# Optimization experiments

Hardware: AMD Instinct MI355X
Metric: run time of the kernel (lower is better)

The kernel has to match this reference:

```python
"""One inference step of a bidirectional hybrid diffusion / flow-matching trunk (DEPTH layers), run for
(i) a context pass over new requests and (ii) a denoising step over noisy latent tokens, with shared weights.

Layer l (sandwich RMSNorm, adaLN shift/scale/gate from SiLU(cond) @ w_mod[l]):
  even l: one combined input projection -> [bidirectional chunked GLA heads | windowed GQA heads with sink]
          -> concatenated -> one output projection
  odd  l: multi-head latent attention (low-rank q / kv, decoupled 2-D rotary key)
  every l: squared-ReLU MLP (hidden 4*D_MODEL)
Context tokens are modulated by c_ctx and read only context tokens; latent tokens read all context tokens
(and, for GLA, start each direction's scan from that direction's final context state).

Inputs:
  x_prompt       (BATCH, SEQ, D_MODEL)
  x_sample       (DEC_BATCH, DEC_SEQ, D_MODEL)
  state_gla_fwd  (DEC_BATCH, N_AB, H_A, DK_A, DV_A)   final forward context scan state per even layer
  state_gla_bwd  (DEC_BATCH, N_AB, H_A, DK_A, DV_A)   final backward context scan state per even layer
  cache_swa_k    (DEC_BATCH, N_AB, PAST_LEN, KV_B, D_B) context keys of windowed GQA (no rotary)
  cache_swa_v    (DEC_BATCH, N_AB, PAST_LEN, KV_B, D_B) context values of windowed GQA
  cache_mla_ckv  (DEC_BATCH, N_C, PAST_LEN, KV_LORA)  normalised compressed context kv latent per odd layer
  cache_mla_kr   (DEC_BATCH, N_C, PAST_LEN, ROPE_C)   decoupled context key (no rotary) per odd layer
  c              (DEC_BATCH, D_MODEL), c_ctx (D_MODEL,), then weights.
Output tuple:
  (y_prompt (BATCH, SEQ, D_MODEL), y_sample (DEC_BATCH, DEC_SEQ, D_MODEL),
   new_state_gla_fwd (BATCH, N_AB, H_A, DK_A, DV_A), new_state_gla_bwd (BATCH, N_AB, H_A, DK_A, DV_A),
   new_cache_swa_k (BATCH, N_AB, SEQ, KV_B, D_B), new_cache_swa_v (BATCH, N_AB, SEQ, KV_B, D_B),
   new_cache_mla_ckv (BATCH, N_C, SEQ, KV_LORA), new_cache_mla_kr (BATCH, N_C, SEQ, ROPE_C))
"""
import jax
import jax.numpy as jnp
from jax import lax

D_MODEL = 1024
BATCH = 16
SEQ = 256
DEPTH = 4
DEC_BATCH = 2
DEC_SEQ = 1024
PAST_LEN = 512

GRID_W = 64
N_AB = (DEPTH + 1) // 2
N_C = DEPTH // 2
D_FF = 4 * D_MODEL
EPS = 1e-6
ROPE_BASE = 10000.0
Q_BLOCK = 128
H_A = 4
DK_A = D_MODEL // 16
DV_A = D_MODEL // 8
GK_RANK = 16
GATE_NORM = 16.0
GLA_CHUNK = 64
H_B = 8
KV_B = 2
G_B = H_B // KV_B
D_B = 64
WINDOW = 128
WIN_BLOCK = 128
AB_SPLITS = (H_A * DK_A, H_A * DK_A, H_A * DV_A, H_A * DV_A, 2 * GK_RANK, H_B * D_B, KV_B * D_B, KV_B * D_B)
AB_IN = 2 * H_A * DK_A + 2 * H_A * DV_A + 2 * GK_RANK + H_B * D_B + 2 * KV_B * D_B
MIX_AB = H_A * DV_A + H_B * D_B
H_C = 16
NOPE_C = 64
ROPE_C = 32
V_C = 64
Q_LORA = 384
KV_LORA = 256
DOWN_C = Q_LORA + KV_LORA + ROPE_C


def rmsnorm(x, g):
    xf = x.astype(jnp.float32)
    y = xf * lax.rsqrt(jnp.mean(xf * xf, axis=-1, keepdims=True) + EPS)
    return (y * g.astype(jnp.float32)).astype(x.dtype)


def split_last(x, sizes):
    out, o = [], 0
    for s in sizes:
        out.append(x[..., o:o + s])
        o += s
    return out


def rope_2d(x, rows, cols):
    hd = x.shape[-1]
    nf = hd // 4
    inv = ROPE_BASE ** (-jnp.arange(nf, dtype=jnp.float32) / nf)
    ang = jnp.stack([rows[:, None] * inv, cols[:, None] * inv], axis=1)
    ang = ang.reshape((ang.shape[0],) + (1,) * (x.ndim - 3) + (2, nf))
    cos, sin = jnp.cos(ang), jnp.sin(ang)
    xr = x.astype(jnp.float32).reshape(x.shape[:-1] + (2, 2, nf))
    x1, x2 = xr[..., 0, :], xr[..., 1, :]
    out = jnp.stack([x1 * cos - x2 * sin, x1 * sin + x2 * cos], axis=-2)
    return out.reshape(x.shape).astype(x.dtype)


def adaln(cvec, w_mod, b_mod):
    m = jax.nn.silu(cvec) @ w_mod + b_mod
    m = m.reshape(cvec.shape[0], 1, 6, D_MODEL)
    return [m[:, :, i] for i in range(6)]


def pre(x, g, shift, scale):
    return rmsnorm(x, g) * (1 + scale) + shift


def post(x, out, g, gate):
    return x + gate * rmsnorm(out, g)


def sq_relu_mlp(h, w1, w2):
    return jnp.square(jax.nn.relu(h @ w1)) @ w2


def gla_chunked(q, k, v, g, s0):
    B, L, H, _ = q.shape
    dv = v.shape[-1]
    nc = L // GLA_CHUNK

    def chunks(a):
        return a.astype(jnp.float32).reshape(B, nc, GLA_CHUNK, H, a.shape[-1]).transpose(1, 0, 3, 2, 4)

    causal = jnp.tril(jnp.ones((GLA_CHUNK, GLA_CHUNK), dtype=bool))

    def step(s, inp):
        qc, kc, vc, gc = inp
        b = jnp.cumsum(gc, axis=2)
        o_inter = jnp.einsum('bhtd,bhde->bhte', qc * jnp.exp(b), s)
        diff = b[:, :, :, None, :] - b[:, :, None, :, :]
        decay = jnp.exp(jnp.where(causal[:, :, None], diff, -jnp.inf))
        att = jnp.einsum('bhtsd,bhsd->bhts', qc[:, :, :, None, :] * decay, kc)
        o_intra = jnp.einsum('bhts,bhse->bhte', att, vc)
        b_last = b[:, :, -1:, :]
        s_new = jnp.exp(b_last[:, :, 0, :])[..., None] * s + jnp.einsum('bhsd,bhse->bhde', kc * jnp.exp(b_last - b), vc)
        return s_new, o_inter + o_intra

    s_fin, o = lax.scan(step, s0.astype(jnp.float32), (chunks(q), chunks(k), chunks(v), chunks(g)))
    o = o.transpose(1, 0, 3, 2, 4).reshape(B, L, H, dv)
    return o, s_fin


def dense_attn(q, k, v, scale, sink=None):
    B, Lq, KV, G, d = q.shape
    nb = Lq // Q_BLOCK
    qb = q.reshape(B, nb, Q_BLOCK, KV, G, d).transpose(1, 0, 2, 3, 4, 5)

    def block(qblk):
        s = jnp.einsum('bqkgd,bskd->bkgqs', qblk, k).astype(jnp.float32) * scale
        if sink is not None:
            sk = jnp.broadcast_to(sink.astype(jnp.float32).reshape(1, KV, G, 1, 1), s.shape[:-1] + (1,))
            p = jax.nn.softmax(jnp.concatenate([sk, s], axis=-1), axis=-1)[..., 1:]
        else:
            p = jax.nn.softmax(s, axis=-1)
        return jnp.einsum('bkgqs,bskd->bqkgd', p.astype(v.dtype), v)

    o = lax.map(block, qb)
    return o.transpose(1, 0, 2, 3, 4, 5).reshape(B, Lq, KV, G, v.shape[-1])


def banded_attn(q, k, v, k_ctx, v_ctx, scale, sink):
    B, L, KV, G, d = q.shape
    W = WIN_BLOCK
    nb = L // W
    Lc = k_ctx.shape[1]
    qb = q.reshape(B, nb, W, KV, G, d)

    def band(a):
        ap = jnp.pad(a, ((0, 0), (W, W), (0, 0), (0, 0))).reshape(B, nb + 2, W, KV, a.shape[-1])
        return jnp.concatenate([ap[:, :-2], ap[:, 1:-1], ap[:, 2:]], axis=2)

    kb, vb = band(k), band(v)
    qi = jnp.arange(L).reshape(nb, W)
    ki = jnp.arange(nb)[:, None] * W - W + jnp.arange(3 * W)[None, :]
    mask = (ki[:, None, :] >= 0) & (ki[:, None, :] < L) & (jnp.abs(qi[:, :, None] - ki[:, None, :]) <= WINDOW)
    s_loc = jnp.einsum('bnqkgd,bnskd->bnkgqs', qb, kb).astype(jnp.float32) * scale
    s_loc = jnp.where(mask[None, :, None, None], s_loc, -jnp.inf)
    s_ctx = jnp.einsum('bnqkgd,bckd->bnkgqc', qb, k_ctx).astype(jnp.float32) * scale
    s_sink = jnp.broadcast_to(sink.astype(jnp.float32).reshape(1, 1, KV, G, 1, 1), s_ctx.shape[:-1] + (1,))
    p = jax.nn.softmax(jnp.concatenate([s_sink, s_ctx, s_loc], axis=-1), axis=-1)
    p_ctx = p[..., 1:1 + Lc].astype(v.dtype)
    p_loc = p[..., 1 + Lc:].astype(v.dtype)
    o = jnp.einsum('bnkgqc,bckd->bnqkgd', p_ctx, v_ctx) + jnp.einsum('bnkgqs,bnskd->bnqkgd', p_loc, vb)
    return o.reshape(B, L, KV, G, v.shape[-1])


def mixer_ab(h, w_in, w_gk_f, b_gk_f, w_gk_b, b_gk_b, g_gla, sink, w_out, ctx=None, pos=None):
    B, L, _ = h.shape
    q_a, k_a, v_a, g_a, gk_lo, q_b, k_b, v_b = split_last(h @ w_in, AB_SPLITS)
    q_a = q_a.reshape(B, L, H_A, DK_A) * (DK_A ** -0.5)
    k_a = k_a.reshape(B, L, H_A, DK_A)
    v_a = v_a.reshape(B, L, H_A, DV_A)

    def log_decay(lo, w, b):
        return (jax.nn.log_sigmoid((lo @ w + b).astype(jnp.float32)) / GATE_NORM).reshape(B, L, H_A, DK_A)

    ld_f = log_decay(gk_lo[..., :GK_RANK], w_gk_f, b_gk_f)
    ld_b = log_decay(gk_lo[..., GK_RANK:], w_gk_b, b_gk_b)
    if ctx is None:
        s0_f = jnp.zeros((B, H_A, DK_A, DV_A), jnp.float32)
        s0_b = jnp.zeros((B, H_A, DK_A, DV_A), jnp.float32)
    else:
        s0_f, s0_b, k_ctx, v_ctx = ctx
    rev = lambda a: jnp.flip(a, axis=1)
    o_fwd, s_fwd = gla_chunked(q_a, k_a, v_a, ld_f, s0_f)
    o_bwd, s_bwd = gla_chunked(rev(q_a), rev(k_a), rev(v_a), rev(ld_b), s0_b)
    o_gla = (o_fwd + rev(o_bwd)).astype(h.dtype)
    o_gla = rmsnorm(o_gla, g_gla) * jax.nn.silu(g_a.reshape(B, L, H_A, DV_A))

    q_b = q_b.reshape(B, L, H_B, D_B)
    k_b = k_b.reshape(B, L, KV_B, D_B)
    v_b = v_b.reshape(B, L, KV_B, D_B)
    scale = D_B ** -0.5
    sink_g = sink.reshape(KV_B, G_B)
    if ctx is None:
        o_swa = dense_attn(q_b.reshape(B, L, KV_B, G_B, D_B), k_b, v_b, scale, sink_g)
        new = (s_fwd.astype(h.dtype), s_bwd.astype(h.dtype), k_b, v_b)
    else:
        rows, cols = pos
        q_b = rope_2d(q_b, rows, cols)
        k_b = rope_2d(k_b, rows, cols)
        o_swa = banded_attn(q_b.reshape(B, L, KV_B, G_B, D_B), k_b, v_b, k_ctx, v_ctx, scale, sink_g)
        new = None
    out = jnp.concatenate([o_gla.reshape(B, L, H_A * DV_A), o_swa.reshape(B, L, H_B * D_B)], axis=-1) @ w_out
    return out, new


def mla_expand(c_kv, k_rope, w_ukv):
    B, L, _ = c_kv.shape
    kv = (c_kv @ w_ukv).reshape(B, L, H_C, NOPE_C + V_C)
    k = jnp.concatenate([kv[..., :NOPE_C], jnp.broadcast_to(k_rope[:, :, None, :], (B, L, H_C, ROPE_C))], axis=-1)
    return k, kv[..., NOPE_C:]


def mixer_c(h, w_down, g_q, g_kv, w_uq, w_ukv, w_o, ctx=None, pos=None):
    B, L, _ = h.shape
    c_q, c_kv, k_rope = split_last(h @ w_down, (Q_LORA, KV_LORA, ROPE_C))
    q = (rmsnorm(c_q, g_q) @ w_uq).reshape(B, L, H_C, NOPE_C + ROPE_C)
    c_kv = rmsnorm(c_kv, g_kv)
    if ctx is None:
        k, v = mla_expand(c_kv, k_rope, w_ukv)
        new = (c_kv, k_rope)
    else:
        rows, cols = pos
        q = jnp.concatenate([q[..., :NOPE_C], rope_2d(q[..., NOPE_C:], rows, cols)], axis=-1)
        k, v = mla_expand(c_kv, rope_2d(k_rope, rows, cols), w_ukv)
        ckv_ctx, kr_ctx = ctx
        k_c, v_c = mla_expand(ckv_ctx, kr_ctx, w_ukv)
        k = jnp.concatenate([k_c, k], axis=1)
        v = jnp.concatenate([v_c, v], axis=1)
        new = None
    o = dense_attn(q[:, :, :, None, :], k, v, (NOPE_C + ROPE_C) ** -0.5)
    return o.reshape(B, L, H_C * V_C) @ w_o, new


def setup_inputs(seed: int = 0) -> dict:
    key = jax.random.key(seed)
    ks = jax.random.split(key, 32)

    def nrm(k, shape, scale):
        return jax.random.normal(k, shape, jnp.float32) * scale

    return {
        'x_prompt': nrm(ks[0], (BATCH, SEQ, D_MODEL), 1.0),
        'x_sample': nrm(ks[1], (DEC_BATCH, DEC_SEQ, D_MODEL), 1.0),
        'state_gla_fwd': nrm(ks[2], (DEC_BATCH, N_AB, H_A, DK_A, DV_A), 0.5),
        'state_gla_bwd': nrm(ks[3], (DEC_BATCH, N_AB, H_A, DK_A, DV_A), 0.5),
        'cache_swa_k': nrm(ks[4], (DEC_BATCH, N_AB, PAST_LEN, KV_B, D_B), 1.0),
        'cache_swa_v': nrm(ks[5], (DEC_BATCH, N_AB, PAST_LEN, KV_B, D_B), 1.0),
        'cache_mla_ckv': nrm(ks[6], (DEC_BATCH, N_C, PAST_LEN, KV_LORA), 1.0),
        'cache_mla_kr': nrm(ks[7], (DEC_BATCH, N_C, PAST_LEN, ROPE_C), 1.0),
        'c': nrm(ks[8], (DEC_BATCH, D_MODEL), 1.0),
        'c_ctx': nrm(ks[9], (D_MODEL,), 1.0),
        'w_mod': nrm(ks[10], (DEPTH, D_MODEL, 6 * D_MODEL), 0.5 * D_MODEL ** -0.5),
        'b_mod': nrm(ks[11], (DEPTH, 6 * D_MODEL), 0.02),
        'g_norm': 1.0 + nrm(ks[12], (DEPTH, 4, D_MODEL), 0.05),
        'w_ff1': nrm(ks[13], (DEPTH, D_MODEL, D_FF), D_MODEL ** -0.5),
        'w_ff2': nrm(ks[14], (DEPTH, D_FF, D_MODEL), D_FF ** -0.5),
        'w_in_ab': nrm(ks[15], (N_AB, D_MODEL, AB_IN), D_MODEL ** -0.5),
        'w_gk_f': nrm(ks[16], (N_AB, GK_RANK, H_A * DK_A), GK_RANK ** -0.5),
        'b_gk_f': nrm(ks[17], (N_AB, H_A * DK_A), 0.1),
        'w_gk_b': nrm(ks[18], (N_AB, GK_RANK, H_A * DK_A), GK_RANK ** -0.5),
        'b_gk_b': nrm(ks[19], (N_AB, H_A * DK_A), 0.1),
        'g_gla': 1.0 + nrm(ks[20], (N_AB, DV_A), 0.05),
        'swa_sink': nrm(ks[21], (N_AB, H_B), 0.5),
        'w_out_ab': nrm(ks[22], (N_AB, MIX_AB, D_MODEL), MIX_AB ** -0.5),
        'w_mla_down': nrm(ks[23], (N_C, D_MODEL, DOWN_C), D_MODEL ** -0.5),
        'g_mla_q': 1.0 + nrm(ks[24], (N_C, Q_LORA), 0.05),
        'g_mla_kv': 1.0 + nrm(ks[25], (N_C, KV_LORA), 0.05),
        'w_mla_uq': nrm(ks[26], (N_C, Q_LORA, H_C * (NOPE_C + ROPE_C)), Q_LORA ** -0.5),
        'w_mla_ukv': nrm(ks[27], (N_C, KV_LORA, H_C * (NOPE_C + V_C)), KV_LORA ** -0.5),
        'w_mla_o': nrm(ks[28], (N_C, H_C * V_C, D_MODEL), (H_C * V_C) ** -0.5),
    }


def reference(x_prompt, x_sample, state_gla_fwd, state_gla_bwd, cache_swa_k, cache_swa_v, cache_mla_ckv,
              cache_mla_kr, c, c_ctx, w_mod, b_mod, g_norm, w_ff1, w_ff2, w_in_ab, w_gk_f, b_gk_f, w_gk_b,
              b_gk_b, g_gla, swa_sink, w_out_ab, w_mla_down, g_mla_q, g_mla_kv, w_mla_uq, w_mla_ukv, w_mla_o):
    n_rows = x_sample.shape[1] // GRID_W
    rows = jnp.repeat(jnp.arange(n_rows, dtype=jnp.float32), GRID_W)
    cols = jnp.tile(jnp.arange(GRID_W, dtype=jnp.float32), n_rows)
    pos = (rows, cols)

    xp, xs = x_prompt, x_sample
    st_f, st_b, sk, sv, ckv, ckr = [], [], [], [], [], []
    for l in range(DEPTH):
        mp = adaln(c_ctx[None, :], w_mod[l], b_mod[l])
        ms = adaln(c, w_mod[l], b_mod[l])
        g = g_norm[l]
        hp = pre(xp, g[0], mp[0], mp[1])
        hs = pre(xs, g[0], ms[0], ms[1])
        i = l // 2
        if l % 2 == 0:
            wts = (w_in_ab[i], w_gk_f[i], b_gk_f[i], w_gk_b[i], b_gk_b[i], g_gla[i], swa_sink[i], w_out_ab[i])
            op, (s_f, s_b, k_c, v_c) = mixer_ab(hp, *wts)
            os_, _ = mixer_ab(hs, *wts, ctx=(state_gla_fwd[:, i], state_gla_bwd[:, i], cache_swa_k[:, i], cache_swa_v[:, i]), pos=pos)
            st_f.append(s_f)
            st_b.append(s_b)
            sk.append(k_c)
            sv.append(v_c)
        else:
            wts = (w_mla_down[i], g_mla_q[i], g_mla_kv[i], w_mla_uq[i], w_mla_ukv[i], w_mla_o[i])
            op, (c_kv, k_r) = mixer_c(hp, *wts)
            os_, _ = mixer_c(hs, *wts, ctx=(cache_mla_ckv[:, i], cache_mla_kr[:, i]), pos=pos)
            ckv.append(c_kv)
            ckr.append(k_r)
        xp = post(xp, op, g[1], mp[2])
        xs = post(xs, os_, g[1], ms[2])
        xp = post(xp, sq_relu_mlp(pre(xp, g[2], mp[3], mp[4]), w_ff1[l], w_ff2[l]), g[3], mp[5])
        xs = post(xs, sq_relu_mlp(pre(xs, g[2], ms[3], ms[4]), w_ff1[l], w_ff2[l]), g[3], ms[5])

    new_state_gla_fwd = jnp.stack(st_f, axis=1)
    new_state_gla_bwd = jnp.stack(st_b, axis=1)
    new_cache_swa_k = jnp.stack(sk, axis=1)
    new_cache_swa_v = jnp.stack(sv, axis=1)
    new_cache_mla_ckv = jnp.stack(ckv, axis=1)
    new_cache_mla_kr = jnp.stack(ckr, axis=1)
    return (xp, xs, new_state_gla_fwd, new_state_gla_bwd, new_cache_swa_k, new_cache_swa_v, new_cache_mla_ckv, new_cache_mla_kr)
```

## Files before the change

### kernel.hip

```cpp
#include <hip/hip_runtime.h>
#include <hip/hip_cooperative_groups.h>
#include <cstdio>
#include <cstdint>
namespace cg = cooperative_groups;

#ifndef MK_ONE_LAUNCH
#define MK_ONE_LAUNCH 1
#endif

#define LAS __attribute__((address_space(3)))
#define GAS __attribute__((address_space(1)))
typedef unsigned short bf16_t;
typedef short bf16x8 __attribute__((ext_vector_type(8)));
typedef float f32x4 __attribute__((ext_vector_type(4)));
typedef float f32x2 __attribute__((ext_vector_type(2)));
typedef unsigned u32x4 __attribute__((ext_vector_type(4)));
typedef unsigned u32x2 __attribute__((ext_vector_type(2)));

constexpr int D = 1024, TP = 4096, TS = 2048, T = TP + TS, FF = 4096;
constexpr int NPROJ = 2336, NPROJ_PAD = 2560, NDOWN = 672, NDOWN_PAD = 768;
constexpr int C_QA = 0, C_KA = 256, C_VA = 512, C_GA = 1024, C_LO = 1536, C_QB = 1568, C_KB = 2080, C_VB = 2208;
constexpr float EPS = 1e-6f;
constexpr int NTHREADS = 512, NWAVES = 8;
constexpr int LDS_BYTES = 147456;

constexpr size_t O_X = 0, O_SF = 6291456, O_SB = 7340032, O_CK = 8388608, O_CV = 9437184, O_CKV = 10485760, O_CKR = 12582912;

constexpr size_t MiB = 1u << 20;
constexpr size_t WS_WFF1 = 0, WS_WFF2 = 32 * MiB, WS_WIN = 64 * MiB, WS_WOUT = 74 * MiB, WS_WDOWN = 78 * MiB, WS_WUQ = 81 * MiB,
                 WS_WUKV = 84 * MiB, WS_WO = 86 * MiB, WS_MOD = 90 * MiB, WS_TAB = 91 * MiB, WS_CSK = 92 * MiB, WS_CSV = 93 * MiB,
                 WS_H = 94 * MiB, WS_MIX = 106 * MiB, WS_OUT = 118 * MiB, WS_U = 166 * MiB, WS_PROJ = 214 * MiB, WS_CTL = 250 * MiB;
constexpr size_t CTL_BYTES = 16384;
constexpr size_t WS_LOC = WS_U, WS_DEC = WS_U + 24 * MiB;
constexpr size_t WS_Q = WS_U, WS_KVX = WS_U + 18 * MiB;
constexpr size_t WS_DOWN = WS_PROJ, WS_CQ = WS_PROJ + 18 * MiB, WS_CKV = WS_PROJ + 23 * MiB, WS_KR = WS_PROJ + 27 * MiB;
constexpr size_t OUT_SPLIT = (size_t)T * D;
constexpr size_t DOWN_SPLIT = (WS_DOWN - WS_OUT) / 4;

__device__ __forceinline__ unsigned f2bf(float f) { unsigned u = __builtin_bit_cast(unsigned, f); return (u + 0x7fffu + ((u >> 16) & 1u)) >> 16; }
__device__ __forceinline__ unsigned pk2(float lo, float hi) { return f2bf(lo) | (f2bf(hi) << 16); }
__device__ __forceinline__ float bf2f(unsigned short b) { return __builtin_bit_cast(float, (unsigned)b << 16); }
__device__ __forceinline__ float bflo(unsigned w) { return __builtin_bit_cast(float, w << 16); }
__device__ __forceinline__ float bfhi(unsigned w) { return __builtin_bit_cast(float, w & 0xffff0000u); }
__device__ __forceinline__ void unpack8(const u32x4 v, float* f) {
    f[0] = bflo(v.x); f[1] = bfhi(v.x); f[2] = bflo(v.y); f[3] = bfhi(v.y); f[4] = bflo(v.z); f[5] = bfhi(v.z); f[6] = bflo(v.w); f[7] = bfhi(v.w);
}
__device__ __forceinline__ u32x4 pack8(const float* f) { u32x4 o; o.x = pk2(f[0], f[1]); o.y = pk2(f[2], f[3]); o.z = pk2(f[4], f[5]); o.w = pk2(f[6], f[7]); return o; }
__device__ __forceinline__ float wave_sum(float v) {
#pragma unroll
    for (int o = 1; o < 64; o <<= 1) v += __shfl_xor(v, o);
    return v;
}
__device__ __forceinline__ float xor16_max(float x) { const unsigned u = __builtin_bit_cast(unsigned, x); auto r = __builtin_amdgcn_permlane16_swap(u, u, false, false); return fmaxf(__builtin_bit_cast(float, (unsigned)r[0]), __builtin_bit_cast(float, (unsigned)r[1])); }
__device__ __forceinline__ float xor32_max(float x) { const unsigned u = __builtin_bit_cast(unsigned, x); auto r = __builtin_amdgcn_permlane32_swap(u, u, false, false); return fmaxf(__builtin_bit_cast(float, (unsigned)r[0]), __builtin_bit_cast(float, (unsigned)r[1])); }
__device__ __forceinline__ float xor16_add(float x) { const unsigned u = __builtin_bit_cast(unsigned, x); auto r = __builtin_amdgcn_permlane16_swap(u, u, false, false); return __builtin_bit_cast(float, (unsigned)r[0]) + __builtin_bit_cast(float, (unsigned)r[1]); }
__device__ __forceinline__ float xor32_add(float x) { const unsigned u = __builtin_bit_cast(unsigned, x); auto r = __builtin_amdgcn_permlane32_swap(u, u, false, false); return __builtin_bit_cast(float, (unsigned)r[0]) + __builtin_bit_cast(float, (unsigned)r[1]); }
__device__ __forceinline__ unsigned cvtpk(float lo, float hi) { unsigned r; asm volatile("v_cvt_pk_bf16_f32 %0, %1, %2" : "=v"(r) : "v"(lo), "v"(hi)); return r; }
__device__ __forceinline__ float silu_f(float x) { return x / (1.f + __expf(-x)); }

namespace pg8 {
constexpr int BM = 256, BK = 64, HALF = 128, HTB = HALF * BK * 2, NXCD = 8, WGM = 8;
__host__ __device__ __forceinline__ int lds_byte(int r, int c) { const int st = (r >> 4) * 2 + (c >> 5), rr = r & 15, cc = c & 31, ob = rr * 64 + cc * 2; return st * 1024 + (ob ^ (((ob >> 9) & 1) << 5)); }
__host__ __device__ __forceinline__ void stage_rc(int b, int& R, int& C) { const int st = b / 1024, sb = b % 1024, swz = sb ^ (((sb >> 9) & 1) << 5); R = (st >> 1) * 16 + swz / 64; C = (st & 1) * 32 + (swz % 64) / 2; }
__host__ __device__ __forceinline__ int perm32(int rho) { const int n = rho >> 4, i = rho & 15; return 8 * (i >> 2) + 4 * n + (i & 3); }

struct Unit { int pm, pn; };
struct Gemm { const bf16_t* A; const bf16_t* Bt; int M, N, K, lda, ldb, npn, a_split; };

struct StaticOrder {
    int nM, nN, nwg, G, c;
    __device__ void init(int M, int N, int G_, int c_) { nM = M / BM; nN = N / BM; nwg = nM * nN; G = G_; c = c_; }
    __device__ bool next(int i, Unit& u) const {
        const long L = (long)i * G + c; if (L >= nwg) return false;
        int wgid = (int)L; { const int q = nwg / NXCD, r = nwg % NXCD, xcd = wgid % NXCD, off = wgid / NXCD; wgid = (xcd < r ? xcd * (q + 1) : r * (q + 1) + (xcd - r) * q) + off; }
        const int nig = WGM * nN, gid = wgid / nig, fm = gid * WGM, gsz = (nM - fm) < WGM ? (nM - fm) : WGM;
        u.pm = fm + ((wgid % nig) % gsz); u.pn = (wgid % nig) / gsz; return true;
    }
};

__device__ __forceinline__ unsigned cvt_pk_bf16(float lo, float hi) { unsigned r; asm volatile("v_cvt_pk_bf16_f32 %0, %1, %2" : "=v"(r) : "v"(lo), "v"(hi)); return r; }

template <int ACT  > struct EpiBf16 {
    static constexpr bool PERM = true;
    bf16_t* O; int ldc;
    __device__ __forceinline__ void operator()(const f32x4 (&acc)[2][2][4][2], const Unit& u, int wr, int wc, int fr, int fq) const {
        const int row0 = u.pm * BM + wr * 64 + fr, col0 = u.pn * BM + wc * 32 + 8 * fq;
#pragma unroll
        for (int ai = 0; ai < 2; ++ai)
#pragma unroll
            for (int m = 0; m < 4; ++m) { __builtin_amdgcn_sched_barrier(0); bf16_t* rowp = O + (size_t)(row0 + ai * HALF + m * 16) * ldc + col0;
#pragma unroll
                for (int bj = 0; bj < 2; ++bj) { f32x4 v0 = acc[ai][bj][m][0], v1 = acc[ai][bj][m][1];
                    if (ACT == 1) {
#pragma unroll
                        for (int j = 0; j < 4; ++j) { float a = fmaxf(v0[j], 0.f), b = fmaxf(v1[j], 0.f); v0[j] = a * a; v1[j] = b * b; } }
                    u32x4 w; w.x = cvt_pk_bf16(v0[0], v0[1]); w.y = cvt_pk_bf16(v0[2], v0[3]); w.z = cvt_pk_bf16(v1[0], v1[1]); w.w = cvt_pk_bf16(v1[2], v1[3]);
                    *(u32x4*)(rowp + bj * HALF) = w; } }
    }
};
struct EpiProj {
    static constexpr bool PERM = true;
    bf16_t* O; float* outp; int li;
    __device__ __forceinline__ void operator()(const f32x4 (&acc)[2][2][4][2], const Unit& u, int wr, int wc, int fr, int fq) const {
        const int row0 = u.pm * BM + wr * 64 + fr, col0 = u.pn * BM + wc * 32 + 8 * fq;
#pragma unroll
        for (int ai = 0; ai < 2; ++ai)
#pragma unroll
            for (int m = 0; m < 4; ++m) { __builtin_amdgcn_sched_barrier(0); const int row = row0 + ai * HALF + m * 16; bf16_t* rowp = O + (size_t)row * NPROJ_PAD + col0;
#pragma unroll
                for (int bj = 0; bj < 2; ++bj) { const f32x4 v0 = acc[ai][bj][m][0], v1 = acc[ai][bj][m][1];
                    u32x4 w; w.x = cvt_pk_bf16(v0[0], v0[1]); w.y = cvt_pk_bf16(v0[2], v0[3]); w.z = cvt_pk_bf16(v1[0], v1[1]); w.w = cvt_pk_bf16(v1[2], v1[3]);
                    *(u32x4*)(rowp + bj * HALF) = w;
                    const int col = col0 + bj * HALF;
                    if (row < TP && col >= C_KB && col < NPROJ) {
                        const int b = row >> 8, t = row & 255;
                        float* dst = outp + ((col < C_VB) ? (O_CK - C_KB) : (O_CV - C_VB)) + ((size_t)((b * 2 + li) * 256 + t)) * 128 + col;
                        *(f32x4*)dst = v0; *(f32x4*)(dst + 4) = v1; } } }
    }
};
struct EpiF32 {
    static constexpr bool PERM = true;
    float* O; int ldc; int npn; size_t split_stride;
    __device__ __forceinline__ void operator()(const f32x4 (&acc)[2][2][4][2], const Unit& u, int wr, int wc, int fr, int fq) const {
        const int s = u.pn / npn, pn = u.pn - s * npn;
        float* base = O + (size_t)s * split_stride;
        const int row0 = u.pm * BM + wr * 64 + fr, col0 = pn * BM + wc * 32 + 8 * fq;
#pragma unroll
        for (int ai = 0; ai < 2; ++ai)
#pragma unroll
            for (int m = 0; m < 4; ++m) { __builtin_amdgcn_sched_barrier(0); float* rowp = base + (size_t)(row0 + ai * HALF + m * 16) * ldc + col0;
#pragma unroll
                for (int bj = 0; bj < 2; ++bj) { *(f32x4*)(rowp + bj * HALF) = acc[ai][bj][m][0]; *(f32x4*)(rowp + bj * HALF + 4) = acc[ai][bj][m][1]; } }
    }
};

template <class Epi, class Sched>
__device__ __forceinline__ void gemm_phase(LAS unsigned char* lds, const Gemm g, const Sched& S, const Epi& E, const int tid) {
    const int wid = __builtin_amdgcn_readfirstlane(tid >> 6), lane = tid & 63, wr = wid >> 2, wc = wid & 3, fr = lane & 15, fq = lane >> 4;
    const int K = g.K, nt = K / BK;
    unsigned voffA[2], voffB[2];
#pragma unroll
    for (int i = 0; i < 2; ++i) { int R, C; stage_rc(tid * 16 + i * 8192, R, C); const int Rb = Epi::PERM ? ((R & ~31) + perm32(R & 31)) : R;
        voffA[i] = (unsigned)(R * g.lda + C) * 2u; voffB[i] = (unsigned)(Rb * g.ldb + C) * 2u; }
    const size_t kstep = (size_t)(BK * 2);
    const size_t hstepA = (size_t)HALF * g.lda * 2, hstepB = (size_t)HALF * g.ldb * 2;
    const size_t tstepA = 2 * hstepA, tstepB = 2 * hstepB;
    const unsigned ldsw = (unsigned)wid * 1024u;
    const int aoff = lds_byte(wr * 64 + fr, fq * 8), boff = lds_byte(wc * 32 + fr, fq * 8);
#define PG8_SA(b, h) (((b) * 2 + (h)) * HTB)
#define PG8_SB(b, h) ((4 + (b) * 2 + (h)) * HTB)
#define PG8_STAGE(bufoff, gbase, voff) do { _Pragma("unroll") for (int _i = 0; _i < 2; ++_i) \
        __builtin_amdgcn_global_load_lds((const unsigned*)((const char*)(gbase) + (voff)[_i]), (LAS unsigned*)(lds + (bufoff) + ldsw + _i * 8192), 16, 0, 0); } while (0)
#define PG8_LDA(dst, b, h) do { _Pragma("unroll") for (int m = 0; m < 4; ++m) _Pragma("unroll") for (int k = 0; k < 2; ++k) dst[m][k] = *(const LAS bf16x8*)(lds + PG8_SA(b, h) + aoff + m * 2048 + k * 1024); } while (0)
#define PG8_LDB(dst, b, h) do { _Pragma("unroll") for (int n = 0; n < 2; ++n) _Pragma("unroll") for (int k = 0; k < 2; ++k) dst[n][k] = *(const LAS bf16x8*)(lds + PG8_SB(b, h) + boff + n * 2048 + k * 1024); } while (0)
#define PG8_MMA(ai, bj, At, Bt) do { __builtin_amdgcn_s_setprio(1); _Pragma("unroll") for (int m = 0; m < 4; ++m) _Pragma("unroll") for (int n = 0; n < 2; ++n) _Pragma("unroll") for (int k = 0; k < 2; ++k) \
        acc[ai][bj][m][n] = __builtin_amdgcn_mfma_f32_16x16x32_bf16(Bt[n][k], At[m][k], acc[ai][bj][m][n], 0, 0, 0); __builtin_amdgcn_s_setprio(0); } while (0)
#define PG8_WAIT_V(n) asm volatile("s_waitcnt vmcnt(" #n ")" ::: "memory")
#define PG8_WAIT_L(n) asm volatile("s_waitcnt lgkmcnt(" #n ")" ::: "memory")
#define PG8_BAR __builtin_amdgcn_s_barrier()
#define PG8_SCHED __builtin_amdgcn_sched_barrier(0)
#define PG8_UA(u) ((const char*)g.A + (size_t)(u).pm * tstepA + (size_t)((u).pn / g.npn) * (size_t)g.a_split * 2)
#define PG8_UB(u) ((const char*)g.Bt + (size_t)(u).pn * tstepB)
    Unit cur, nxt; int ui = 0;
    if (!S.next(0, cur)) return;
    f32x4 acc[2][2][4][2];
#pragma unroll
    for (int a = 0; a < 2; ++a)
#pragma unroll
        for (int b = 0; b < 2; ++b)
#pragma unroll
            for (int m = 0; m < 4; ++m)
#pragma unroll
                for (int n = 0; n < 2; ++n) acc[a][b][m][n] = (f32x4){0.f, 0.f, 0.f, 0.f};
    bf16x8 At[4][2], B0[2][2], B1[2][2];
    const char* cA = PG8_UA(cur); const char* cB = PG8_UB(cur);
    PG8_STAGE(PG8_SB(0, 0), cB, voffB); PG8_STAGE(PG8_SB(0, 1), cB + hstepB, voffB); PG8_STAGE(PG8_SA(0, 0), cA, voffA); PG8_STAGE(PG8_SA(0, 1), cA + hstepA, voffA);
    if (wr == 1) PG8_BAR;
    PG8_WAIT_V(2); PG8_BAR;
    PG8_STAGE(PG8_SB(1, 0), cB + kstep, voffB); PG8_STAGE(PG8_SA(1, 0), cA + kstep, voffA); PG8_STAGE(PG8_SB(1, 1), cB + hstepB + kstep, voffB);
    PG8_WAIT_V(6); PG8_BAR;
    for (;;) {
        const bool has_next = S.next(ui + 1, nxt);
        const char* nA = has_next ? PG8_UA(nxt) : cA; const char* nB = has_next ? PG8_UB(nxt) : cB;
        for (int t = 0; t < nt; t += 2) {
            const bool last = (t == nt - 2);
            const char* a1 = cA + (size_t)(t + 1) * kstep;
            const char* a2 = last ? nA : cA + (size_t)(t + 2) * kstep; const char* b2 = last ? nB : cB + (size_t)(t + 2) * kstep;
            const char* a3 = a2 + kstep; const char* b3 = b2 + kstep;
            PG8_LDB(B0, 0, 0); PG8_LDB(B1, 0, 1); PG8_SCHED; PG8_LDA(At, 0, 0); PG8_STAGE(PG8_SA(1, 1), a1 + hstepA, voffA);
            PG8_WAIT_V(8); PG8_WAIT_L(0); PG8_BAR; PG8_MMA(0, 0, At, B0); PG8_MMA(0, 1, At, B1); PG8_BAR; PG8_SCHED;
            PG8_LDA(At, 0, 1); PG8_STAGE(PG8_SB(0, 0), b2, voffB); PG8_STAGE(PG8_SB(0, 1), b2 + hstepB, voffB); PG8_STAGE(PG8_SA(0, 0), a2, voffA);
            PG8_WAIT_V(8); PG8_WAIT_L(0); PG8_BAR; PG8_MMA(1, 0, At, B0); PG8_MMA(1, 1, At, B1); PG8_BAR; PG8_SCHED;
            PG8_LDB(B0, 1, 0); PG8_LDB(B1, 1, 1); PG8_SCHED; PG8_LDA(At, 1, 0); PG8_STAGE(PG8_SA(0, 1), a2 + hstepA, voffA);
            PG8_WAIT_V(8); PG8_WAIT_L(0); PG8_BAR; PG8_MMA(0, 0, At, B0); PG8_MMA(0, 1, At, B1); PG8_BAR; PG8_SCHED;
            PG8_LDA(At, 1, 1); PG8_STAGE(PG8_SB(1, 0), b3, voffB); PG8_STAGE(PG8_SB(1, 1), b3 + hstepB, voffB); PG8_STAGE(PG8_SA(1, 0), a3, voffA);
            PG8_WAIT_V(8); PG8_WAIT_L(0); PG8_BAR; PG8_MMA(1, 0, At, B0); PG8_MMA(1, 1, At, B1); PG8_BAR; PG8_SCHED;
        }
        if (wr == 0) PG8_BAR;
        E(acc, cur, wr, wc, fr, fq);
        if (!has_next) break;
#pragma unroll
        for (int a = 0; a < 2; ++a)
#pragma unroll
            for (int b = 0; b < 2; ++b)
#pragma unroll
                for (int m = 0; m < 4; ++m)
#pragma unroll
                    for (int n = 0; n < 2; ++n) acc[a][b][m][n] = (f32x4){0.f, 0.f, 0.f, 0.f};
        cur = nxt; cA = nA; cB = nB; ++ui;
        if (wr == 1) PG8_BAR;
    }
    PG8_WAIT_V(0);
    PG8_BAR;
#undef PG8_SA
#undef PG8_SB
#undef PG8_STAGE
#undef PG8_LDA
#undef PG8_LDB
#undef PG8_MMA
#undef PG8_WAIT_V
#undef PG8_WAIT_L
#undef PG8_BAR
#undef PG8_SCHED
#undef PG8_UA
#undef PG8_UB
}
}

struct Args { const float* in[29]; float* out; unsigned char* ws; int ph_lo, ph_hi; };
struct Ctx { unsigned char* ws; float* out; int z, tid, bid, G; };

#define MFMA16(a, b, c) __builtin_amdgcn_mfma_f32_16x16x32_bf16((a), (b), (c), 0, 0, 0)

__device__ __forceinline__ void transpose_item(const float* W, int K, int N, bf16_t* WT, int npad, int ksub, LAS float* scr, int item, int lane) {
    const int nblk = N / 32, kb = item / nblk, nb = item % nblk, k0 = 64 * kb, n0 = 32 * nb;
#pragma unroll 8
    for (int i = 0; i < 32; ++i) { const int kk = 2 * i + (lane >> 5); scr[kk * 33 + (lane & 31)] = W[(size_t)(k0 + kk) * N + n0 + (lane & 31)]; }
    asm volatile("s_waitcnt lgkmcnt(0)" ::: "memory");
    const int c = lane & 7;
    const int ks = k0 / ksub, kin = k0 - ks * ksub;
    bf16_t* dbase = WT + (size_t)ks * npad * ksub + kin + 8 * c;
#pragma unroll
    for (int j = 0; j < 4; ++j) { const int n = (lane >> 3) + 8 * j; const LAS float* s = scr + (8 * c) * 33 + n;
        u32x4 o; o.x = pk2(s[0 * 33], s[1 * 33]); o.y = pk2(s[2 * 33], s[3 * 33]); o.z = pk2(s[4 * 33], s[5 * 33]); o.w = pk2(s[6 * 33], s[7 * 33]);
        *(u32x4*)(dbase + (size_t)(n0 + n) * ksub) = o; }
    asm volatile("s_waitcnt lgkmcnt(0)" ::: "memory");
}

struct MatDesc { const float* W; bf16_t* WT; int K, N, npad, ksub, items; };
__device__ __forceinline__ MatDesc get_mat(const Args& a, const Ctx& cx, int mi) {
    MatDesc m; unsigned char* ws = cx.ws;
    if (mi < 4)       { m.W = (a.in[13] + cx.z) + (size_t)mi * D * FF; m.WT = (bf16_t*)(ws + WS_WFF1) + (size_t)mi * FF * D; m.K = D; m.N = FF; m.npad = FF; m.ksub = D; }
    else if (mi < 8)  { const int l = mi - 4; m.W = (a.in[14] + cx.z) + (size_t)l * FF * D; m.WT = (bf16_t*)(ws + WS_WFF2) + (size_t)l * FF * D; m.K = FF; m.N = D; m.npad = D; m.ksub = FF / 2; }
    else if (mi < 10) { const int i = mi - 8; m.W = (a.in[15] + cx.z) + (size_t)i * D * NPROJ; m.WT = (bf16_t*)(ws + WS_WIN) + (size_t)i * NPROJ_PAD * D; m.K = D; m.N = NPROJ; m.npad = NPROJ_PAD; m.ksub = D; }
    else if (mi < 12) { const int i = mi - 10; m.W = (a.in[22] + cx.z) + (size_t)i * D * D; m.WT = (bf16_t*)(ws + WS_WOUT) + (size_t)i * D * D; m.K = D; m.N = D; m.npad = D; m.ksub = D / 2; }
    else if (mi < 14) { const int i = mi - 12; m.W = (a.in[23] + cx.z) + (size_t)i * D * NDOWN; m.WT = (bf16_t*)(ws + WS_WDOWN) + (size_t)i * NDOWN_PAD * D; m.K = D; m.N = NDOWN; m.npad = NDOWN_PAD; m.ksub = D / 2; }
    else if (mi < 16) { const int i = mi - 14; m.W = (a.in[26] + cx.z) + (size_t)i * 384 * 1536; m.WT = (bf16_t*)(ws + WS_WUQ) + (size_t)i * 1536 * 384; m.K = 384; m.N = 1536; m.npad = 1536; m.ksub = 384; }
    else if (mi < 18) { const int i = mi - 16; m.W = (a.in[27] + cx.z) + (size_t)i * 256 * 2048; m.WT = (bf16_t*)(ws + WS_WUKV) + (size_t)i * 2048 * 256; m.K = 256; m.N = 2048; m.npad = 2048; m.ksub = 256; }
    else              { const int i = mi - 18; m.W = (a.in[28] + cx.z) + (size_t)i * D * D; m.WT = (bf16_t*)(ws + WS_WO) + (size_t)i * D * D; m.K = D; m.N = D; m.npad = D; m.ksub = D / 2; }
    m.items = (m.K / 64) * (m.N / 32);
    return m;
}

__device__ __forceinline__ void prologue(const Args& a, const Ctx& cx, LAS unsigned char* lds) {
    const int tid = cx.tid, lane = tid & 63, wave = tid >> 6, G = cx.G, bid = cx.bid;
    unsigned char* ws = cx.ws;
    {
        LAS float* sc = (LAS float*)lds;
        LAS float* red = (LAS float*)(lds + 12288);
        for (int i = tid; i < 3 * D; i += NTHREADS) { const int g = i >> 10, k = i & 1023; const float v = (g == 0) ? (a.in[9] + cx.z)[k] : (a.in[8] + cx.z)[(g - 1) * D + k]; sc[i] = silu_f(v); }
        __syncthreads();
        float* MOD = (float*)(ws + WS_MOD);
        for (int it = bid; it < 4 * 48; it += G) {
            const int l = it / 48, jb = it % 48, jq = tid & 31, kg = tid >> 5, j = jb * 128 + jq * 4;
            const float* wp = (a.in[10] + cx.z) + ((size_t)l * D + kg * 64) * 6144 + j;
            f32x4 a0 = {0.f, 0.f, 0.f, 0.f}, a1 = a0, a2 = a0;
#pragma unroll 8
            for (int k = 0; k < 64; ++k) { const f32x4 w = *(const f32x4*)(wp + (size_t)k * 6144); const int kk = kg * 64 + k;
                a0 += w * sc[kk]; a1 += w * sc[D + kk]; a2 += w * sc[2 * D + kk]; }
#pragma unroll
            for (int e = 0; e < 4; ++e) { red[(kg * 3 + 0) * 128 + jq * 4 + e] = a0[e]; red[(kg * 3 + 1) * 128 + jq * 4 + e] = a1[e]; red[(kg * 3 + 2) * 128 + jq * 4 + e] = a2[e]; }
            __syncthreads();
            if (tid < 384) { const int g = tid >> 7, jj = tid & 127; float s = 0.f;
#pragma unroll
                for (int q = 0; q < 16; ++q) s += red[(q * 3 + g) * 128 + jj];
                MOD[((size_t)l * 3 + g) * 6144 + jb * 128 + jj] = s + (a.in[11] + cx.z)[(size_t)l * 6144 + jb * 128 + jj]; }
            __syncthreads();
        }
    }
    __syncthreads();
    {
        LAS float* scr = (LAS float*)(lds + wave * 16384);
        const int gw = bid * NWAVES + wave, NGW = G * NWAVES;
        int base = 0;
        for (int mi = 0; mi < 20; ++mi) {
            const MatDesc m = get_mat(a, cx, mi);
            int first = (gw - base) % NGW; if (first < 0) first += NGW;
            for (int it = first; it < m.items; it += NGW) transpose_item(m.W, m.K, m.N, m.WT, m.npad, m.ksub, scr, it, lane);
            base += m.items;
        }
    }
    {
        const size_t gt = (size_t)bid * NTHREADS + tid, NGT = (size_t)G * NTHREADS;
        for (int i = 0; i < 2; ++i) {
            u32x4* z1 = (u32x4*)((bf16_t*)(ws + WS_WIN) + (size_t)i * NPROJ_PAD * D + (size_t)NPROJ * D);
            for (size_t x = gt; x < (size_t)(NPROJ_PAD - NPROJ) * D / 8; x += NGT) z1[x] = (u32x4){0u, 0u, 0u, 0u};
            for (int ks = 0; ks < 2; ++ks) {
                u32x4* z2 = (u32x4*)((bf16_t*)(ws + WS_WDOWN) + (size_t)i * NDOWN_PAD * D + (size_t)ks * NDOWN_PAD * (D / 2) + (size_t)NDOWN * (D / 2));
                for (size_t x = gt; x < (size_t)(NDOWN_PAD - NDOWN) * (D / 2) / 8; x += NGT) z2[x] = (u32x4){0u, 0u, 0u, 0u}; }
        }
        f32x2* tab64 = (f32x2*)(ws + WS_TAB); f32x2* tab32 = tab64 + 64 * 16;
        for (size_t x = gt; x < 64 * 16; x += NGT) { const int pos = (int)x >> 4, f = (int)x & 15; const float inv = powf(10000.f, -(float)f / 16.f); const float ang = (float)pos * inv; tab64[x] = (f32x2){cosf(ang), sinf(ang)}; }
        for (size_t x = gt; x < 64 * 8; x += NGT) { const int pos = (int)x >> 3, f = (int)x & 7; const float inv = powf(10000.f, -(float)f / 8.f); const float ang = (float)pos * inv; tab32[x] = (f32x2){cosf(ang), sinf(ang)}; }
        bf16_t* csk = (bf16_t*)(ws + WS_CSK); bf16_t* csv = (bf16_t*)(ws + WS_CSV);
        for (size_t x = gt; x < (size_t)2 * 2 * 512 * 128 / 4; x += NGT) {
            const size_t e = x * 4; const int b = (int)(e / (2 * 65536)), i = (int)(e / 65536) & 1; const size_t r = e % 65536;
            const size_t d = ((size_t)(i * 2 + b)) * 65536 + r;
            const f32x4 k = *(const f32x4*)((a.in[4] + cx.z) + e), v = *(const f32x4*)((a.in[5] + cx.z) + e);
            *(u32x2*)(csk + d) = (u32x2){pk2(k[0], k[1]), pk2(k[2], k[3])};
            *(u32x2*)(csv + d) = (u32x2){pk2(v[0], v[1]), pk2(v[2], v[3])};
        }
    }
}

__device__ __forceinline__ int mod_group(int r) { return r < TP ? 0 : 1 + ((r - TP) >> 10); }

__device__ __forceinline__ void pre_rows(const Args& a, const Ctx& cx, int l) {
    const int lane = cx.tid & 63, gw = cx.bid * NWAVES + (cx.tid >> 6), NGW = cx.G * NWAVES;
    const float* MOD = (const float*)(cx.ws + WS_MOD) + (size_t)l * 3 * 6144;
    const float* gA = (a.in[12] + cx.z) + (size_t)l * 4 * D;
    bf16_t* H = (bf16_t*)(cx.ws + WS_H);
    for (int r = gw; r < T; r += NGW) {
        const float* xr = (r < TP) ? (a.in[0] + cx.z) + (size_t)r * D : (a.in[1] + cx.z) + (size_t)(r - TP) * D;
        const float* m = MOD + (size_t)mod_group(r) * 6144;
        f32x4 v[4]; float s = 0.f;
#pragma unroll
        for (int j = 0; j < 4; ++j) { v[j] = *(const f32x4*)(xr + lane * 4 + 256 * j); s += v[j][0] * v[j][0] + v[j][1] * v[j][1] + v[j][2] * v[j][2] + v[j][3] * v[j][3]; }
        const float rstd = rsqrtf(wave_sum(s) * (1.f / D) + EPS);
#pragma unroll
        for (int j = 0; j < 4; ++j) { const int c = lane * 4 + 256 * j;
            const f32x4 g = *(const f32x4*)(gA + c), sh = *(const f32x4*)(m + c), scl = *(const f32x4*)(m + D + c);
            const f32x4 h = v[j] * rstd * g * (scl + 1.f) + sh;
            *(u32x2*)(H + (size_t)r * D + c) = (u32x2){pk2(h[0], h[1]), pk2(h[2], h[3])}; }
    }
}

__device__ __forceinline__ void post_rows(const Args& a, const Ctx& cx, bool x_from_input, const float* gate_base  , const float* gB,
                                          bool has_next, const float* gC, const float* shift_base, const float* scale_base, bool dry) {
    constexpr int RB = 3;
    const int lane = cx.tid & 63, gw = cx.bid * NWAVES + (cx.tid >> 6), NGW = cx.G * NWAVES;
    const float* OUT = (const float*)(cx.ws + WS_OUT);
    bf16_t* H = dry ? (bf16_t*)(cx.ws + WS_U + 24 * MiB) : (bf16_t*)(cx.ws + WS_H);
    float* xout = dry ? (float*)(cx.ws + WS_U) : cx.out;
    for (int rb = gw * RB; rb < T; rb += NGW * RB) {
        f32x4 o[RB][4], x[RB][4]; float s[RB], s2[RB]; size_t mg[RB];
#pragma unroll
        for (int q = 0; q < RB; ++q) { const int r = (rb + q < T) ? rb + q : T - 1;
            const float* xr = x_from_input ? ((r < TP) ? (a.in[0] + cx.z) + (size_t)r * D : (a.in[1] + cx.z) + (size_t)(r - TP) * D) : cx.out + (size_t)r * D;
            mg[q] = (size_t)mod_group(r) * 6144;
#pragma unroll
            for (int j = 0; j < 4; ++j) { const int c = lane * 4 + 256 * j;
                o[q][j] = *(const f32x4*)(OUT + (size_t)r * D + c) + *(const f32x4*)(OUT + OUT_SPLIT + (size_t)r * D + c);
                x[q][j] = *(const f32x4*)(xr + c); } }
#pragma unroll
        for (int q = 0; q < RB; ++q) { float t = 0.f;
#pragma unroll
            for (int j = 0; j < 4; ++j) t += o[q][j][0] * o[q][j][0] + o[q][j][1] * o[q][j][1] + o[q][j][2] * o[q][j][2] + o[q][j][3] * o[q][j][3];
            s[q] = t; }
#pragma unroll
        for (int off = 1; off < 64; off <<= 1) {
#pragma unroll
            for (int q = 0; q < RB; ++q) s[q] += __shfl_xor(s[q], off); }
#pragma unroll
        for (int q = 0; q < RB; ++q) { const int r = rb + q; const float rstd = rsqrtf(s[q] * (1.f / D) + EPS); float t = 0.f;
#pragma unroll
            for (int j = 0; j < 4; ++j) { const int c = lane * 4 + 256 * j;
                const f32x4 g = *(const f32x4*)(gB + c), gt = *(const f32x4*)(gate_base + mg[q] + c);
                x[q][j] = x[q][j] + gt * (o[q][j] * rstd * g);
                if (r < T) *(f32x4*)(xout + (size_t)r * D + c) = x[q][j];
                t += x[q][j][0] * x[q][j][0] + x[q][j][1] * x[q][j][1] + x[q][j][2] * x[q][j][2] + x[q][j][3] * x[q][j][3]; }
            s2[q] = t; }
        if (has_next) {
#pragma unroll
            for (int off = 1; off < 64; off <<= 1) {
#pragma unroll
                for (int q = 0; q < RB; ++q) s2[q] += __shfl_xor(s2[q], off); }
#pragma unroll
            for (int q = 0; q < RB; ++q) { const int r = rb + q; const float rstd2 = rsqrtf(s2[q] * (1.f / D) + EPS);
#pragma unroll
                for (int j = 0; j < 4; ++j) { const int c = lane * 4 + 256 * j;
                    const f32x4 g = *(const f32x4*)(gC + c), sh = *(const f32x4*)(shift_base + mg[q] + c), scl = *(const f32x4*)(scale_base + mg[q] + c);
                    const f32x4 h = x[q][j] * rstd2 * g * (scl + 1.f) + sh;
                    if (r < T) *(u32x2*)(H + (size_t)r * D + c) = (u32x2){pk2(h[0], h[1]), pk2(h[2], h[3])}; } }
        }
    }
}

__device__ __forceinline__ void mla_mid(const Args& a, const Ctx& cx, int i) {
    const int lane = cx.tid & 63, gw = cx.bid * NWAVES + (cx.tid >> 6), NGW = cx.G * NWAVES;
    const float* DOWN = (const float*)(cx.ws + WS_OUT);
    bf16_t* CQ = (bf16_t*)(cx.ws + WS_CQ); bf16_t* CKV = (bf16_t*)(cx.ws + WS_CKV); bf16_t* KR = (bf16_t*)(cx.ws + WS_KR);
    const float* gq = (a.in[24] + cx.z) + (size_t)i * 384; const float* gkv = (a.in[25] + cx.z) + (size_t)i * 256;
    const f32x2* tab32 = (const f32x2*)(cx.ws + WS_TAB) + 64 * 16;
    for (int r = gw; r < T + 1024; r += NGW) {
        if (r < T) {
            const float* dr = DOWN + (size_t)r * NDOWN_PAD;
            float q[6]; float s = 0.f;
#pragma unroll
            for (int j = 0; j < 6; ++j) { q[j] = dr[lane + 64 * j] + dr[DOWN_SPLIT + lane + 64 * j]; s += q[j] * q[j]; }
            const float rq = rsqrtf(wave_sum(s) * (1.f / 384.f) + EPS);
#pragma unroll
            for (int j = 0; j < 6; ++j) CQ[(size_t)r * 384 + lane + 64 * j] = (bf16_t)f2bf(q[j] * rq * gq[lane + 64 * j]);
            float kv[4]; s = 0.f;
#pragma unroll
            for (int j = 0; j < 4; ++j) { kv[j] = dr[384 + lane + 64 * j] + dr[DOWN_SPLIT + 384 + lane + 64 * j]; s += kv[j] * kv[j]; }
            const float rk = rsqrtf(wave_sum(s) * (1.f / 256.f) + EPS);
#pragma unroll
            for (int j = 0; j < 4; ++j) { const float v = kv[j] * rk * gkv[lane + 64 * j]; CKV[(size_t)r * 256 + lane + 64 * j] = (bf16_t)f2bf(v);
                if (r < TP) { const int b = r >> 8, t = r & 255; cx.out[O_CKV + ((size_t)((b * 2 + i) * 256 + t)) * 256 + lane + 64 * j] = v; } }
            if (lane < 32) {
                const float kr = dr[640 + lane] + dr[DOWN_SPLIT + 640 + lane];
                if (r < TP) { const int b = r >> 8, t = r & 255; cx.out[O_CKR + ((size_t)((b * 2 + i) * 256 + t)) * 32 + lane] = kr; KR[(size_t)r * 32 + lane] = (bf16_t)f2bf(kr); }
                else {
                    const int t = (r - TP) & 1023, half = lane >> 4, p = (lane >> 3) & 1, f = lane & 7, pos = half ? (t & 63) : (t >> 6);
                    const float other = dr[640 + (lane ^ 8)] + dr[DOWN_SPLIT + 640 + (lane ^ 8)];
                    const f32x2 cs = tab32[pos * 8 + f];
                    const float v = p ? (other * cs[1] + kr * cs[0]) : (kr * cs[0] - other * cs[1]);
                    KR[(size_t)r * 32 + lane] = (bf16_t)f2bf(v);
                }
            }
        } else {
            const int rr = r - T, b = rr >> 9, j = rr & 511;
            const float* src = (a.in[6] + cx.z) + ((size_t)((b * 2 + i) * 512 + j)) * 256;
#pragma unroll
            for (int q = 0; q < 4; ++q) CKV[(size_t)r * 256 + lane + 64 * q] = (bf16_t)f2bf(src[lane + 64 * q]);
            if (lane < 32) KR[(size_t)r * 32 + lane] = (bf16_t)f2bf((a.in[7] + cx.z)[((size_t)((b * 2 + i) * 512 + j)) * 32 + lane]);
        }
    }
}

struct KSeg { const bf16_t* K; int kstride; const bf16_t* K2; int k2stride; const bf16_t* V; int vstride; int k_lo, k_hi; int rope; int mask; };
struct AttnArgs { const bf16_t* Q; int qstride; int qpos0; int qrope  ; int nseg; KSeg seg0, seg1;
                  float m0, l0, scale; bf16_t* O; int ostride; const f32x2* tab64; const f32x2* tab32; };

__device__ __forceinline__ u32x4 rope8(const u32x4 own, const u32x4 partner, int p, const f32x2* tab) {
    float a[8], b[8], o[8]; unpack8(own, a); unpack8(partner, b);
#pragma unroll
    for (int e = 0; e < 8; ++e) { const f32x2 cs = tab[e]; o[e] = p ? (b[e] * cs[1] + a[e] * cs[0]) : (a[e] * cs[0] - b[e] * cs[1]); }
    return pack8(o);
}

template <int DQK>
__device__ __forceinline__ void attn_unit(LAS unsigned char* lds, const AttnArgs& A, const int tid) {
    constexpr int KT = 64;
    constexpr int QS = DQK + 8, VS = KT + 8, NCH = DQK / 8, NKS = DQK / 32, KCH = KT * NCH, KPT = (KCH + NTHREADS - 1) / NTHREADS, VPT = KT / 64, NT = KT / 16;
    LAS bf16_t* Qs = (LAS bf16_t*)lds;
    LAS bf16_t* Ks = Qs + 128 * QS;
    LAS bf16_t* VT = Ks + 2 * KT * QS;
    const int lane = tid & 63, w = tid >> 6, fr = lane & 15, fq = lane >> 4;
    const int n0 = (A.seg0.k_hi - A.seg0.k_lo) / KT, n1 = (A.nseg > 1) ? ((A.seg1.k_hi - A.seg1.k_lo) / KT) : 0, ntiles = n0 + n1;
    int kkey[KPT], kch[KPT];
#pragma unroll
    for (int i = 0; i < KPT; ++i) { const int c = tid + i * NTHREADS; kkey[i] = c / NCH; kch[i] = c % NCH; }
    const int vkey = tid & 63, vch = tid >> 6;
    u32x4 kr[KPT], kp[KPT], vr[VPT]; int pf_kt = 0, pf_rope = 0, pf_mask = 0;
#define ATT_PREFETCH(j) do { const bool s0_ = (j) < n0; const KSeg S = s0_ ? A.seg0 : A.seg1; const int kt = s0_ ? (A.seg0.k_lo + KT * (j)) : (A.seg1.k_lo + KT * ((j) - n0)); \
        _Pragma("unroll") for (int i = 0; i < KPT; ++i) if (tid + i * NTHREADS < KCH) { const int d0 = kch[i] * 8; \
            if (DQK == 96 && kch[i] >= 8) kr[i] = *(const u32x4*)(S.K2 + (size_t)(kt + kkey[i]) * S.k2stride + (d0 - 64)); \
            else { const bf16_t* src = S.K + (size_t)(kt + kkey[i]) * S.kstride; kr[i] = *(const u32x4*)(src + d0); if (DQK == 64 && S.rope) kp[i] = *(const u32x4*)(src + (d0 ^ 16)); } } \
        _Pragma("unroll") for (int i = 0; i < VPT; ++i) vr[i] = *(const u32x4*)(S.V + (size_t)(kt + vkey + 64 * i) * S.vstride + vch * 8); \
        pf_kt = kt; pf_rope = S.rope; pf_mask = S.mask; } while (0)
#define ATT_WRITE(buf) do { LAS bf16_t* Kb = Ks + (buf) * KT * QS; LAS bf16_t* Vb = VT + (buf) * 64 * VS; \
        _Pragma("unroll") for (int i = 0; i < KPT; ++i) if (tid + i * NTHREADS < KCH) { u32x4 v = kr[i]; \
            if (DQK == 64 && pf_rope) { const int t = pf_kt + kkey[i], ch = kch[i], half = ch >> 2, p = (ch >> 1) & 1, f0 = (ch & 1) * 8, pos = half ? (t & 63) : (t >> 6); v = rope8(v, kp[i], p, A.tab64 + pos * 16 + f0); } \
            *(LAS u32x4*)(Kb + kkey[i] * QS + kch[i] * 8) = v; } \
        _Pragma("unroll") for (int i = 0; i < VPT; ++i) { LAS bf16_t* dst = Vb + (vch * 8) * VS + vkey + 64 * i; const u32x4 v = vr[i]; \
          dst[0 * VS] = (bf16_t)(v.x & 0xffff); dst[1 * VS] = (bf16_t)(v.x >> 16); dst[2 * VS] = (bf16_t)(v.y & 0xffff); dst[3 * VS] = (bf16_t)(v.y >> 16); \
          dst[4 * VS] = (bf16_t)(v.z & 0xffff); dst[5 * VS] = (bf16_t)(v.z >> 16); dst[6 * VS] = (bf16_t)(v.w & 0xffff); dst[7 * VS] = (bf16_t)(v.w >> 16); } } while (0)
    ATT_PREFETCH(0);
    __syncthreads();
    for (int c = tid; c < 128 * NCH; c += NTHREADS) {
        const int qi = c / NCH, ch = c % NCH, d0 = ch * 8;
        const bf16_t* src = A.Q + (size_t)qi * A.qstride;
        u32x4 v = *(const u32x4*)(src + d0);
        const int t = A.qpos0 + qi;
        if (A.qrope == 1) { const int half = ch >> 2, p = (ch >> 1) & 1, f0 = (ch & 1) * 8, pos = half ? (t & 63) : (t >> 6);
            const u32x4 pv = *(const u32x4*)(src + (d0 ^ 16)); v = rope8(v, pv, p, A.tab64 + pos * 16 + f0); }
        else if (A.qrope == 2 && ch >= 8) { const int c2 = ch - 8, half = c2 >> 1, p = c2 & 1, pos = half ? (t & 63) : (t >> 6);
            const u32x4 pv = *(const u32x4*)(src + 64 + ((c2 ^ 1) * 8)); v = rope8(v, pv, p, A.tab32 + pos * 8); }
        *(LAS u32x4*)(Qs + qi * QS + d0) = v;
    }
    ATT_WRITE(0);
    int cur_kt = pf_kt, cur_mask = pf_mask;
    if (ntiles > 1) ATT_PREFETCH(1);
    __syncthreads();
    bf16x8 Qf[NKS];
#pragma unroll
    for (int ks = 0; ks < NKS; ++ks) Qf[ks] = *(const LAS bf16x8*)(Qs + (w * 16 + fr) * QS + ks * 32 + fq * 8);
    const float scl2 = A.scale * 1.4426950408889634f;
    float m = (A.m0 > -1e29f) ? A.m0 * 1.4426950408889634f : A.m0, l = (fq == 0) ? A.l0 : 0.f;
    f32x4 Oa[4];
#pragma unroll
    for (int dt = 0; dt < 4; ++dt) Oa[dt] = (f32x4){0.f, 0.f, 0.f, 0.f};
    const int qp = A.qpos0 + w * 16 + fr;
    for (int j = 0; j < ntiles; ++j) {
        const LAS bf16_t* Kb = Ks + (j & 1) * KT * QS; const LAS bf16_t* Vb = VT + (j & 1) * 64 * VS;
        f32x4 st[NT];
#pragma unroll
        for (int nt = 0; nt < NT; ++nt) { st[nt] = (f32x4){0.f, 0.f, 0.f, 0.f};
#pragma unroll
            for (int ks = 0; ks < NKS; ++ks) { const bf16x8 kf = *(const LAS bf16x8*)(Kb + (nt * 16 + fr) * QS + ks * 32 + fq * 8); st[nt] = MFMA16(kf, Qf[ks], st[nt]); } }
        float mx = -1e30f;
#pragma unroll
        for (int nt = 0; nt < NT; ++nt)
#pragma unroll
            for (int jj = 0; jj < 4; ++jj) { float sc = st[nt][jj] * scl2;
                if (cur_mask) { const int kpos = cur_kt + nt * 16 + fq * 4 + jj; const int dd = qp - kpos; if (dd > 128 || dd < -128) sc = -1e30f; }
                st[nt][jj] = sc; mx = fmaxf(mx, sc); }
        mx = xor16_max(mx); mx = xor32_max(mx);
        const float mn = fmaxf(m, mx), alpha = __builtin_amdgcn_exp2f(m - mn);
        float rs = 0.f;
#pragma unroll
        for (int nt = 0; nt < NT; ++nt)
#pragma unroll
            for (int jj = 0; jj < 4; ++jj) { const float pe = __builtin_amdgcn_exp2f(st[nt][jj] - mn); st[nt][jj] = pe; rs += pe; }
        l = l * alpha + rs; m = mn;
#pragma unroll
        for (int dt = 0; dt < 4; ++dt) Oa[dt] = Oa[dt] * alpha;
#pragma unroll
        for (int kk = 0; kk < KT / 32; ++kk) {
            u32x4 pb; pb.x = cvtpk(st[2 * kk][0], st[2 * kk][1]); pb.y = cvtpk(st[2 * kk][2], st[2 * kk][3]); pb.z = cvtpk(st[2 * kk + 1][0], st[2 * kk + 1][1]); pb.w = cvtpk(st[2 * kk + 1][2], st[2 * kk + 1][3]);
            const bf16x8 pf = __builtin_bit_cast(bf16x8, pb);
#pragma unroll
            for (int dt = 0; dt < 4; ++dt) {
                const LAS bf16_t* vp = Vb + (dt * 16 + fr) * VS + 32 * kk + fq * 4;
                const u32x2 v0 = *(const LAS u32x2*)vp, v1 = *(const LAS u32x2*)(vp + 16);
                const u32x4 vv = {v0.x, v0.y, v1.x, v1.y};
                Oa[dt] = MFMA16(__builtin_bit_cast(bf16x8, vv), pf, Oa[dt]);
            }
        }
        if (j + 1 < ntiles) { ATT_WRITE((j + 1) & 1); cur_kt = pf_kt; cur_mask = pf_mask; if (j + 2 < ntiles) ATT_PREFETCH(j + 2); }
        __syncthreads();
    }
#undef ATT_PREFETCH
#undef ATT_WRITE
    l = xor16_add(l); l = xor32_add(l);
    const float inv = 1.f / l;
    bf16_t* op = A.O + (size_t)(w * 16 + fr) * A.ostride + fq * 4;
#pragma unroll
    for (int dt = 0; dt < 4; ++dt) *(u32x2*)(op + dt * 16) = (u32x2){pk2(Oa[dt][0] * inv, Oa[dt][1] * inv), pk2(Oa[dt][2] * inv, Oa[dt][3] * inv)};
}

__device__ __forceinline__ void swa_unit(const Args& a, const Ctx& cx, LAS unsigned char* lds, int i, int u) {
    const bf16_t* PROJ = (const bf16_t*)(cx.ws + WS_PROJ); bf16_t* MIX = (bf16_t*)(cx.ws + WS_MIX);
    AttnArgs A;
    A.tab64 = (const f32x2*)(cx.ws + WS_TAB); A.tab32 = A.tab64 + 64 * 16;
    A.qstride = NPROJ_PAD; A.ostride = D; A.scale = 0.125f; A.l0 = 1.f;
    if (u < 128) {
        const int b = u >> 6, hq = (u >> 3) & 7, qt = u & 7, kv = hq >> 2, row0 = TP + b * 1024, q0 = qt * 128;
        A.Q = PROJ + (size_t)(row0 + q0) * NPROJ_PAD + C_QB + hq * 64; A.qpos0 = q0; A.qrope = 1; A.nseg = 2;
        A.m0 = (a.in[21] + cx.z)[i * 8 + hq];
        const bf16_t* csk = (const bf16_t*)(cx.ws + WS_CSK) + ((size_t)(i * 2 + b)) * 65536 + kv * 64;
        const bf16_t* csv = (const bf16_t*)(cx.ws + WS_CSV) + ((size_t)(i * 2 + b)) * 65536 + kv * 64;
        A.seg0 = KSeg{csk, 128, nullptr, 0, csv, 128, 0, 512, 0, 0};
        const int lo = q0 - 128 < 0 ? 0 : q0 - 128, hi = q0 + 256 > 1024 ? 1024 : q0 + 256;
        A.seg1 = KSeg{PROJ + (size_t)row0 * NPROJ_PAD + C_KB + kv * 64, NPROJ_PAD, nullptr, 0, PROJ + (size_t)row0 * NPROJ_PAD + C_VB + kv * 64, NPROJ_PAD, lo, hi, 1, 1};
        A.O = MIX + (size_t)(row0 + q0) * D + 512 + hq * 64;
    } else {
        const int v = u - 128, b = v >> 4, hq = (v >> 1) & 7, qt = v & 1, kv = hq >> 2, row0 = b * 256, q0 = qt * 128;
        A.Q = PROJ + (size_t)(row0 + q0) * NPROJ_PAD + C_QB + hq * 64; A.qpos0 = q0; A.qrope = 0; A.nseg = 1;
        A.m0 = (a.in[21] + cx.z)[i * 8 + hq];
        A.seg0 = KSeg{PROJ + (size_t)row0 * NPROJ_PAD + C_KB + kv * 64, NPROJ_PAD, nullptr, 0, PROJ + (size_t)row0 * NPROJ_PAD + C_VB + kv * 64, NPROJ_PAD, 0, 256, 0, 0};
        A.seg1 = A.seg0;
        A.O = MIX + (size_t)(row0 + q0) * D + 512 + hq * 64;
    }
    attn_unit<64>(lds, A, cx.tid);
}

__device__ __forceinline__ void mla_unit(const Args& a, const Ctx& cx, LAS unsigned char* lds, int u) {
    const bf16_t* Q = (const bf16_t*)(cx.ws + WS_Q); const bf16_t* KVX = (const bf16_t*)(cx.ws + WS_KVX); const bf16_t* KR = (const bf16_t*)(cx.ws + WS_KR);
    bf16_t* MIX = (bf16_t*)(cx.ws + WS_MIX);
    AttnArgs A;
    A.tab64 = (const f32x2*)(cx.ws + WS_TAB); A.tab32 = A.tab64 + 64 * 16;
    A.qstride = 1536; A.ostride = D; A.scale = 0.10206207261596577f; A.l0 = 0.f; A.m0 = -1e30f;
    if (u < 256) {
        const int b = u >> 7, h = (u >> 3) & 15, qt = u & 7, row0 = TP + b * 1024, q0 = qt * 128, crow0 = T + b * 512;
        A.Q = Q + (size_t)(row0 + q0) * 1536 + h * 96; A.qpos0 = q0; A.qrope = 2; A.nseg = 2;
        A.seg0 = KSeg{KVX + (size_t)crow0 * 2048 + h * 128, 2048, KR + (size_t)crow0 * 32, 32, KVX + (size_t)crow0 * 2048 + h * 128 + 64, 2048, 0, 512, 0, 0};
        A.seg1 = KSeg{KVX + (size_t)row0 * 2048 + h * 128, 2048, KR + (size_t)row0 * 32, 32, KVX + (size_t)row0 * 2048 + h * 128 + 64, 2048, 0, 1024, 0, 0};
        A.O = MIX + (size_t)(row0 + q0) * D + h * 64;
    } else {
        const int v = u - 256, b = v >> 5, h = (v >> 1) & 15, qt = v & 1, row0 = b * 256, q0 = qt * 128;
        A.Q = Q + (size_t)(row0 + q0) * 1536 + h * 96; A.qpos0 = q0; A.qrope = 0; A.nseg = 1;
        A.seg0 = KSeg{KVX + (size_t)row0 * 2048 + h * 128, 2048, KR + (size_t)row0 * 32, 32, KVX + (size_t)row0 * 2048 + h * 128 + 64, 2048, 0, 256, 0, 0};
        A.seg1 = A.seg0;
        A.O = MIX + (size_t)(row0 + q0) * D + h * 64;
    }
    attn_unit<96>(lds, A, cx.tid);
}

constexpr int GL_G = 0;
constexpr int GL_STF = 32768, GL_STB = 51200;
constexpr int GL_LO = 32768, GL_WF = 40960, GL_WB = 45056, GL_BF = 49152, GL_BB = 49408;
constexpr int GL_QF = 69632, GL_KF = 78848, GL_QB = 88064, GL_KB = 97280;
constexpr int GL_VT = 106496;
constexpr int GL_AF = 124928, GL_AB = 134144;

__device__ __forceinline__ void gla_gates(const Args& a, const Ctx& cx, LAS unsigned char* lds, int i, int tok0, int h) {
    const int tid = cx.tid;
    const bf16_t* PROJ = (const bf16_t*)(cx.ws + WS_PROJ);
    LAS float* LO = (LAS float*)(lds + GL_LO); LAS float* WF = (LAS float*)(lds + GL_WF); LAS float* WB = (LAS float*)(lds + GL_WB);
    LAS float* BF = (LAS float*)(lds + GL_BF); LAS float* BB = (LAS float*)(lds + GL_BB);
    LAS float* Gf = (LAS float*)(lds + GL_G); LAS float* Gb = Gf + 4096;
    { const int t = tid >> 3, j0 = (tid & 7) * 4; const u32x2 v = *(const u32x2*)(PROJ + (size_t)(tok0 + t) * NPROJ_PAD + C_LO + j0);
      LO[t * 32 + j0] = bflo(v.x); LO[t * 32 + j0 + 1] = bfhi(v.x); LO[t * 32 + j0 + 2] = bflo(v.y); LO[t * 32 + j0 + 3] = bfhi(v.y); }
    for (int x = tid; x < 1024; x += NTHREADS) { const int r = x >> 6, d = x & 63;
        WF[x] = (a.in[16] + cx.z)[((size_t)i * 16 + r) * 256 + h * 64 + d]; WB[x] = (a.in[18] + cx.z)[((size_t)i * 16 + r) * 256 + h * 64 + d]; }
    if (tid < 64) { BF[tid] = (a.in[17] + cx.z)[i * 256 + h * 64 + tid]; BB[tid] = (a.in[19] + cx.z)[i * 256 + h * 64 + tid]; }
    __syncthreads();
    { const int d = tid & 63, tg = tid >> 6;
      LAS float* SEG = (LAS float*)(lds + GL_LO + 8192 + 8192 + 1024);
      float wf[16], wb[16];
#pragma unroll
      for (int r = 0; r < 16; ++r) { wf[r] = WF[r * 64 + d]; wb[r] = WB[r * 64 + d]; }
      const float bfv = BF[d], bbv = BB[d];
      float gf[8], gb[8];
#pragma unroll
      for (int tt = 0; tt < 8; ++tt) { const int t = tg * 8 + tt; float xf = bfv, xb = bbv;
#pragma unroll
          for (int r = 0; r < 16; ++r) { xf += LO[t * 32 + r] * wf[r]; xb += LO[t * 32 + 16 + r] * wb[r]; }
          gf[tt] = (fminf(xf, 0.f) - log1pf(__expf(-fabsf(xf)))) * (1.f / 16.f); gb[tt] = (fminf(xb, 0.f) - log1pf(__expf(-fabsf(xb)))) * (1.f / 16.f); }
#pragma unroll
      for (int tt = 1; tt < 8; ++tt) gf[tt] += gf[tt - 1];
#pragma unroll
      for (int tt = 6; tt >= 0; --tt) gb[tt] += gb[tt + 1];
      SEG[tg * 64 + d] = gf[7]; SEG[512 + tg * 64 + d] = gb[0];
      __syncthreads();
      float offf = 0.f, offb = 0.f;
#pragma unroll
      for (int q = 0; q < 8; ++q) { const float a_ = SEG[q * 64 + d], b_ = SEG[512 + q * 64 + d]; offf += (q < tg) ? a_ : 0.f; offb += (q > tg) ? b_ : 0.f; }
#pragma unroll
      for (int tt = 0; tt < 8; ++tt) { const int t = tg * 8 + tt; Gf[t * 64 + d] = gf[tt] + offf; Gb[t * 64 + d] = gb[tt] + offb; } }
    __syncthreads();
}

__device__ __forceinline__ void gla_load_vt(const bf16_t* PROJ, LAS unsigned char* lds, int tok0, int h, const int tid) {
    const int s = tid & 63, e0 = (tid >> 6) * 16;
    LAS bf16_t* VT = (LAS bf16_t*)(lds + GL_VT);
    const bf16_t* src = PROJ + (size_t)(tok0 + s) * NPROJ_PAD + C_VA + h * 128 + e0;
#pragma unroll
    for (int q = 0; q < 2; ++q) { const u32x4 v = *(const u32x4*)(src + q * 8); LAS bf16_t* dst = VT + (e0 + q * 8) * 72 + s;
        dst[0 * 72] = (bf16_t)(v.x & 0xffff); dst[1 * 72] = (bf16_t)(v.x >> 16); dst[2 * 72] = (bf16_t)(v.y & 0xffff); dst[3 * 72] = (bf16_t)(v.y >> 16);
        dst[4 * 72] = (bf16_t)(v.z & 0xffff); dst[5 * 72] = (bf16_t)(v.z >> 16); dst[6 * 72] = (bf16_t)(v.w & 0xffff); dst[7 * 72] = (bf16_t)(v.w >> 16); }
}

__device__ __forceinline__ void gla_local_unit(const Args& a, const Ctx& cx, LAS unsigned char* lds, int i, int u) {
    const int cg_ = u >> 2, h = u & 3, tok0 = cg_ * 64, tid = cx.tid, lane = tid & 63, w = tid >> 6, fr = lane & 15, fq = lane >> 4;
    const bf16_t* PROJ = (const bf16_t*)(cx.ws + WS_PROJ);
    float* LOC = (float*)(cx.ws + WS_LOC); float* DEC = (float*)(cx.ws + WS_DEC);
    __syncthreads();
    gla_gates(a, cx, lds, i, tok0, h);
    LAS float* Gf = (LAS float*)(lds + GL_G); LAS float* Gb = Gf + 4096;
    LAS bf16_t* KTf = (LAS bf16_t*)(lds + GL_KF); LAS bf16_t* KTb = (LAS bf16_t*)(lds + GL_KB);
    LAS bf16_t* VT = (LAS bf16_t*)(lds + GL_VT);
    { const int s = tid >> 3, d0 = (tid & 7) * 8; const u32x4 kv = *(const u32x4*)(PROJ + (size_t)(tok0 + s) * NPROJ_PAD + C_KA + h * 64 + d0);
      float k[8]; unpack8(kv, k);
#pragma unroll
      for (int e = 0; e < 8; ++e) { const int d = d0 + e;
          KTf[d * 72 + s] = (bf16_t)f2bf(k[e] * __expf(Gf[63 * 64 + d] - Gf[s * 64 + d]));
          KTb[d * 72 + s] = (bf16_t)f2bf(k[e] * __expf(Gb[d] - Gb[s * 64 + d])); } }
    gla_load_vt(PROJ, lds, tok0, h, tid);
    if (tid < 128) { const int dir = tid >> 6, d = tid & 63; DEC[((size_t)(dir * 96 + cg_) * 4 + h) * 64 + d] = __expf(dir ? Gb[d] : Gf[63 * 64 + d]); }
    __syncthreads();
    const int dir = w >> 2, dtile = w & 3;
    const LAS bf16_t* KT = dir ? KTb : KTf;
    bf16x8 af[2];
#pragma unroll
    for (int ks = 0; ks < 2; ++ks) af[ks] = *(const LAS bf16x8*)(KT + (dtile * 16 + fr) * 72 + ks * 32 + fq * 8);
    float* dst = LOC + ((size_t)(dir * 96 + cg_) * 4 + h) * 8192;
#pragma unroll
    for (int et = 0; et < 8; ++et) { f32x4 acc = {0.f, 0.f, 0.f, 0.f};
#pragma unroll
        for (int ks = 0; ks < 2; ++ks) { const bf16x8 bfv = *(const LAS bf16x8*)(VT + (et * 16 + fr) * 72 + ks * 32 + fq * 8); acc = MFMA16(af[ks], bfv, acc); }
#pragma unroll
        for (int j = 0; j < 4; ++j) dst[(dtile * 16 + fq * 4 + j) * 128 + et * 16 + fr] = acc[j]; }
}

__device__ __forceinline__ void gla_out_unit(const Args& a, const Ctx& cx, LAS unsigned char* lds, int i, int u) {
    const int cg_ = u >> 2, h = u & 3, tok0 = cg_ * 64, tid = cx.tid, lane = tid & 63, w = tid >> 6, fr = lane & 15, fq = lane >> 4;
    const bf16_t* PROJ = (const bf16_t*)(cx.ws + WS_PROJ); bf16_t* MIX = (bf16_t*)(cx.ws + WS_MIX);
    const float* LOC = (const float*)(cx.ws + WS_LOC); const float* DEC = (const float*)(cx.ws + WS_DEC);
    __syncthreads();
    gla_gates(a, cx, lds, i, tok0, h);
    LAS float* Gf = (LAS float*)(lds + GL_G); LAS float* Gb = Gf + 4096;
    const bool samp = cg_ >= 64;
    const int b = samp ? (cg_ - 64) >> 4 : cg_ >> 2, c = samp ? (cg_ - 64) & 15 : cg_ & 3, nc = samp ? 16 : 4, cbase = cg_ - c;
    {
        const int d = tid >> 3, e0 = (tid & 7) * 16;
        f32x4 Sf[4], Sb[4];
        if (samp) { const float* s0f = (a.in[2] + cx.z) + ((size_t)((b * 2 + i) * 4 + h)) * 8192 + d * 128 + e0; const float* s0b = (a.in[3] + cx.z) + ((size_t)((b * 2 + i) * 4 + h)) * 8192 + d * 128 + e0;
#pragma unroll
            for (int q = 0; q < 4; ++q) { Sf[q] = *(const f32x4*)(s0f + q * 4); Sb[q] = *(const f32x4*)(s0b + q * 4); } }
        else {
#pragma unroll
            for (int q = 0; q < 4; ++q) { Sf[q] = (f32x4){0.f, 0.f, 0.f, 0.f}; Sb[q] = Sf[q]; } }
        for (int j = 0; j < c; ++j) { const size_t ix = (size_t)(0 * 96 + cbase + j) * 4 + h; const float dec = DEC[ix * 64 + d]; const float* lp = LOC + ix * 8192 + d * 128 + e0;
#pragma unroll
            for (int q = 0; q < 4; ++q) Sf[q] = Sf[q] * dec + *(const f32x4*)(lp + q * 4); }
        for (int j = nc - 1; j > c; --j) { const size_t ix = (size_t)(1 * 96 + cbase + j) * 4 + h; const float dec = DEC[ix * 64 + d]; const float* lp = LOC + ix * 8192 + d * 128 + e0;
#pragma unroll
            for (int q = 0; q < 4; ++q) Sb[q] = Sb[q] * dec + *(const f32x4*)(lp + q * 4); }
        if (!samp) {
            if (c == nc - 1) { const size_t ix = (size_t)(0 * 96 + cg_) * 4 + h; const float dec = DEC[ix * 64 + d]; const float* lp = LOC + ix * 8192 + d * 128 + e0;
                float* o = cx.out + O_SF + ((size_t)((b * 2 + i) * 4 + h)) * 8192 + d * 128 + e0;
#pragma unroll
                for (int q = 0; q < 4; ++q) *(f32x4*)(o + q * 4) = Sf[q] * dec + *(const f32x4*)(lp + q * 4); }
            if (c == 0) { const size_t ix = (size_t)(1 * 96 + cg_) * 4 + h; const float dec = DEC[ix * 64 + d]; const float* lp = LOC + ix * 8192 + d * 128 + e0;
                float* o = cx.out + O_SB + ((size_t)((b * 2 + i) * 4 + h)) * 8192 + d * 128 + e0;
#pragma unroll
                for (int q = 0; q < 4; ++q) *(f32x4*)(o + q * 4) = Sb[q] * dec + *(const f32x4*)(lp + q * 4); }
        }
        LAS bf16_t* STf = (LAS bf16_t*)(lds + GL_STF); LAS bf16_t* STb = (LAS bf16_t*)(lds + GL_STB);
#pragma unroll
        for (int q = 0; q < 4; ++q)
#pragma unroll
            for (int e = 0; e < 4; ++e) { STf[(e0 + q * 4 + e) * 72 + d] = (bf16_t)f2bf(Sf[q][e]); STb[(e0 + q * 4 + e) * 72 + d] = (bf16_t)f2bf(Sb[q][e]); }
    }
    {
        const int t = tid >> 3, d0 = (tid & 7) * 8;
        const u32x4 qv = *(const u32x4*)(PROJ + (size_t)(tok0 + t) * NPROJ_PAD + C_QA + h * 64 + d0);
        const u32x4 kv = *(const u32x4*)(PROJ + (size_t)(tok0 + t) * NPROJ_PAD + C_KA + h * 64 + d0);
        float q[8], k[8], o1[8], o2[8], o3[8], o4[8]; unpack8(qv, q); unpack8(kv, k);
#pragma unroll
        for (int e = 0; e < 8; ++e) { const float gf = Gf[t * 64 + d0 + e], gb = Gb[t * 64 + d0 + e];
            o1[e] = q[e] * 0.125f * __expf(gf); o2[e] = k[e] * __expf(-gf); o3[e] = q[e] * 0.125f * __expf(gb); o4[e] = k[e] * __expf(-gb); }
        *(LAS u32x4*)((LAS bf16_t*)(lds + GL_QF) + t * 72 + d0) = pack8(o1);
        *(LAS u32x4*)((LAS bf16_t*)(lds + GL_KF) + t * 72 + d0) = pack8(o2);
        *(LAS u32x4*)((LAS bf16_t*)(lds + GL_QB) + t * 72 + d0) = pack8(o3);
        *(LAS u32x4*)((LAS bf16_t*)(lds + GL_KB) + t * 72 + d0) = pack8(o4);
    }
    gla_load_vt(PROJ, lds, tok0, h, tid);
    __syncthreads();
    {
        const int dir = w >> 2, tt = w & 3;
        const LAS bf16_t* Qm = (const LAS bf16_t*)(lds + (dir ? GL_QB : GL_QF)); const LAS bf16_t* Km = (const LAS bf16_t*)(lds + (dir ? GL_KB : GL_KF));
        LAS bf16_t* AT = (LAS bf16_t*)(lds + (dir ? GL_AB : GL_AF));
        bf16x8 af[2];
#pragma unroll
        for (int ks = 0; ks < 2; ++ks) af[ks] = *(const LAS bf16x8*)(Qm + (tt * 16 + fr) * 72 + ks * 32 + fq * 8);
#pragma unroll
        for (int st = 0; st < 4; ++st) { f32x4 acc = {0.f, 0.f, 0.f, 0.f};
#pragma unroll
            for (int ks = 0; ks < 2; ++ks) { const bf16x8 bfv = *(const LAS bf16x8*)(Km + (st * 16 + fr) * 72 + ks * 32 + fq * 8); acc = MFMA16(af[ks], bfv, acc); }
#pragma unroll
            for (int j = 0; j < 4; ++j) { const int t = tt * 16 + fq * 4 + j, s = st * 16 + fr; const bool keep = dir ? (s >= t) : (s <= t);
                AT[t * 72 + s] = (bf16_t)f2bf(keep ? acc[j] : 0.f); } }
    }
    __syncthreads();
    {
        const int tt = w & 3, eg = w >> 2;
        LAS float* OS = (LAS float*)(lds + GL_G);
        const LAS bf16_t* VT = (const LAS bf16_t*)(lds + GL_VT);
        bf16x8 a1[2], a2[2], a3[2], a4[2];
#pragma unroll
        for (int ks = 0; ks < 2; ++ks) { const int off = (tt * 16 + fr) * 72 + ks * 32 + fq * 8;
            a1[ks] = *(const LAS bf16x8*)((const LAS bf16_t*)(lds + GL_QF) + off); a2[ks] = *(const LAS bf16x8*)((const LAS bf16_t*)(lds + GL_AF) + off);
            a3[ks] = *(const LAS bf16x8*)((const LAS bf16_t*)(lds + GL_QB) + off); a4[ks] = *(const LAS bf16x8*)((const LAS bf16_t*)(lds + GL_AB) + off); }
        f32x4 accs[4];
#pragma unroll
        for (int q = 0; q < 4; ++q) { const int et = eg * 4 + q; f32x4 acc = {0.f, 0.f, 0.f, 0.f};
#pragma unroll
            for (int ks = 0; ks < 2; ++ks) { const int off = (et * 16 + fr) * 72 + ks * 32 + fq * 8;
                const bf16x8 b1 = *(const LAS bf16x8*)((const LAS bf16_t*)(lds + GL_STF) + off), b2 = *(const LAS bf16x8*)(VT + off), b3 = *(const LAS bf16x8*)((const LAS bf16_t*)(lds + GL_STB) + off);
                acc = MFMA16(a1[ks], b1, acc); acc = MFMA16(a2[ks], b2, acc); acc = MFMA16(a3[ks], b3, acc); acc = MFMA16(a4[ks], b2, acc); }
            accs[q] = acc; }
#pragma unroll
        for (int q = 0; q < 4; ++q)
#pragma unroll
            for (int j = 0; j < 4; ++j) OS[(tt * 16 + fq * 4 + j) * 128 + (eg * 4 + q) * 16 + fr] = accs[q][j];
    }
    __syncthreads();
    {
        const int t = tid >> 3, e0 = (tid & 7) * 16;
        const LAS float* OS = (const LAS float*)(lds + GL_G);
        float o[16]; float ss = 0.f;
#pragma unroll
        for (int e = 0; e < 16; ++e) { o[e] = OS[t * 128 + e0 + e]; ss += o[e] * o[e]; }
        ss += __shfl_xor(ss, 1); ss += __shfl_xor(ss, 2); ss += __shfl_xor(ss, 4);
        const float rstd = rsqrtf(ss * (1.f / 128.f) + EPS);
        const bf16_t* gp = PROJ + (size_t)(tok0 + t) * NPROJ_PAD + C_GA + h * 128 + e0;
        const float* gg = (a.in[20] + cx.z) + i * 128 + e0;
        float gt[16]; unpack8(*(const u32x4*)gp, gt); unpack8(*(const u32x4*)(gp + 8), gt + 8);
#pragma unroll
        for (int e = 0; e < 16; ++e) o[e] = o[e] * rstd * gg[e] * silu_f(gt[e]);
        bf16_t* op = MIX + (size_t)(tok0 + t) * D + h * 128 + e0;
        *(u32x4*)op = pack8(o); *(u32x4*)(op + 8) = pack8(o + 8);
    }
}


#define XB_TMO      128
#define XB_XCNT(j)  (256  + 64 * (j))
#define XB_XSUB(j)  (1280 + 64 * (j))
#define XB_XGEN(j)  (2304 + 64 * (j))
#define XB_TOP      3328
#define XB_TOPGEN   3392
#define XCD_BAR_WORDS 3456
#define XB_SPIN_CAP (1u << 18)
__device__ __forceinline__ unsigned xb_ld(unsigned* p)              { return __hip_atomic_load(p, __ATOMIC_RELAXED, __HIP_MEMORY_SCOPE_AGENT); }
__device__ __forceinline__ unsigned xb_add(unsigned* p, unsigned v) { return __hip_atomic_fetch_add(p, v, __ATOMIC_RELAXED, __HIP_MEMORY_SCOPE_AGENT); }
__device__ __forceinline__ unsigned xb_xcc_id() { return (unsigned)__builtin_amdgcn_s_getreg((3 << 11) | 20) & 0xFu; }
#define XB_SPIN(cond, bar) do { unsigned _sp = 0; while (cond) { __builtin_amdgcn_s_sleep(1); \
    if ((++_sp & 255u) == 0u) { if (xb_ld(&(bar)[XB_TMO])) break; if (_sp > XB_SPIN_CAP) { atomicAdd(&(bar)[XB_TMO], 1u); break; } } } } while (0)
struct XcdBarrier { unsigned* bar; unsigned x; volatile LAS unsigned* st; };
__device__ __forceinline__ XcdBarrier xcd_barrier_post(unsigned* bar, volatile LAS unsigned* st, const int tid) {
    XcdBarrier b; b.bar = bar; b.x = xb_xcc_id(); b.st = st;
    if (tid == 0) (void)xb_add(&bar[XB_XCNT(b.x)], 1u);
    return b;
}
__device__ __forceinline__ void xcd_barrier_complete(unsigned* bar, unsigned x, unsigned& nloc, unsigned& nx) {
    const unsigned G = gridDim.x * gridDim.y * gridDim.z;
    unsigned sum, cnt, mine, sp = 0u;
    for (;;) {
        sum = 0u; cnt = 0u; mine = 0u;
#pragma unroll
        for (unsigned j = 0; j < 16; ++j) { const unsigned c = xb_ld(&bar[XB_XCNT(j)]); sum += c; cnt += (c > 0u) ? 1u : 0u; mine = (j == x) ? c : mine; }
        if (sum == G) break;
        __builtin_amdgcn_s_sleep(1);
        if ((++sp & 255u) == 0u) { if (xb_ld(&bar[XB_TMO])) break; if (sp > XB_SPIN_CAP) { atomicAdd(&bar[XB_TMO], 1u); break; } }
    }
    nloc = mine > 0u ? mine : 1u; nx = cnt > 0u ? cnt : 1u;
}
__device__ __forceinline__ void xcd_barrier(const XcdBarrier& b, const int tid) {
    asm volatile("s_waitcnt vmcnt(0)" ::: "memory");
    __syncthreads();
    if (tid == 0) {
        unsigned* bar = b.bar;
        __builtin_amdgcn_s_waitcnt(0);
        unsigned nloc = b.st[0], nx = b.st[1];
        if (nloc == 0u) { xcd_barrier_complete(bar, b.x, nloc, nx); b.st[0] = nloc; b.st[1] = nx; }
        const unsigned old = xb_add(&bar[XB_XSUB(b.x)], 1u);
        const unsigned gen = old / nloc;
        if (old + 1u == (gen + 1u) * nloc) {
            __builtin_amdgcn_fence(__ATOMIC_RELEASE, "agent");
            asm volatile("s_waitcnt vmcnt(0)" ::: "memory");
            const unsigned og = xb_add(&bar[XB_TOP], 1u);
            const unsigned tg = og / nx;
            if (og + 1u == (tg + 1u) * nx) xb_add(&bar[XB_TOPGEN], 1u);
            else XB_SPIN(xb_ld(&bar[XB_TOPGEN]) == tg, bar);
            __builtin_amdgcn_fence(__ATOMIC_ACQUIRE, "agent");
            xb_add(&bar[XB_XGEN(b.x)], 1u);
            asm volatile("s_waitcnt vmcnt(0)" ::: "memory");
        } else {
            XB_SPIN(xb_ld(&bar[XB_XGEN(b.x)]) == gen, bar);
            __builtin_amdgcn_fence(__ATOMIC_ACQUIRE, "agent");
            asm volatile("s_waitcnt vmcnt(0)" ::: "memory");
        }
    }
    __syncthreads();
}

enum { K_PRO = 0, K_PRE, K_G1, K_A1, K_A2, K_DOWN, K_MID, K_UQKV, K_MLA, K_OUTP, K_POST1, K_FF1, K_FF2, K_POST2 };
constexpr int N_PHASES = 2 + 2 * 8 + 2 * 9;
#ifndef EN_MASK
#define EN_MASK 0xFFFFFFFFu
#endif
#define ENB(k) (((EN_MASK) >> (k)) & 1u)
#ifndef DUP_MASK
#define DUP_MASK 0u
#endif
#ifndef BAR_REPS
#define BAR_REPS 1
#endif

__global__ void __launch_bounds__(NTHREADS, 2) mega_fwd(Args args) {
    extern __shared__ __attribute__((aligned(16))) unsigned char lds_raw[];
    LAS unsigned char* lds = (LAS unsigned char*)lds_raw;
    const int lo = args.ph_lo, hi = args.ph_hi;
    const int wave_s = __builtin_amdgcn_readfirstlane((int)(threadIdx.x >> 6));
#define MY_TID(dst) do { int _l; asm volatile("v_mbcnt_lo_u32_b32 %0, -1, 0\n\tv_mbcnt_hi_u32_b32 %0, -1, %0" : "=v"(_l)); dst = wave_s * 64 + _l; } while (0)
    {
        int tid0; MY_TID(tid0);
        volatile LAS unsigned* bst = (volatile LAS unsigned*)(lds + LDS_BYTES - 64);
        if (tid0 < 2) bst[tid0] = 0u;
        __syncthreads();
        (void)xcd_barrier_post((unsigned*)(args.ws + WS_CTL), bst, tid0);
    }
    for (int p = lo; p < hi; ++p) {
        int kind, l;
        if (p == 0) { kind = K_PRO; l = 0; }
        else if (p == 1) { kind = K_PRE; l = 0; }
        else {
            const int q = p - 2, pair = q / 17, r = q - pair * 17;
            if (r < 8) { l = 2 * pair; kind = (r == 0) ? K_G1 : (r == 1) ? K_A1 : (r == 2) ? K_A2 : (r == 3) ? K_OUTP : (r == 4) ? K_POST1 : (r == 5) ? K_FF1 : (r == 6) ? K_FF2 : K_POST2; }
            else { const int r2 = r - 8; l = 2 * pair + 1; kind = (r2 == 0) ? K_DOWN : (r2 == 1) ? K_MID : (r2 == 2) ? K_UQKV : (r2 == 3) ? K_MLA : (r2 == 4) ? K_OUTP : (r2 == 5) ? K_POST1 : (r2 == 6) ? K_FF1 : (r2 == 7) ? K_FF2 : K_POST2; }
        }
        const int reps = ((DUP_MASK >> kind) & 1u) ? 2 : 1;
        for (int rep = 0; rep < reps; ++rep) {
        if (rep) __syncthreads();
        Ctx cx; cx.z = 0; MY_TID(cx.tid); cx.bid = blockIdx.x; cx.G = gridDim.x;
        asm volatile("" : "+s"(cx.z), "+s"(kind), "+s"(l), "+v"(cx.tid), "+s"(cx.bid), "+s"(cx.G));
        cx.ws = args.ws + cx.z; cx.out = args.out + cx.z;
        unsigned char* ws = cx.ws;
        const int i = l >> 1, G = cx.G, bid = cx.bid;
        switch (kind) {
        case K_PRO: if (ENB(0)) prologue(args, cx, lds); break;
        case K_PRE: if (ENB(1)) pre_rows(args, cx, 0); break;
        case K_G1: if (ENB(2)) {
            pg8::Gemm g{(const bf16_t*)(ws + WS_H), (const bf16_t*)(ws + WS_WIN) + (size_t)i * NPROJ_PAD * D, T, NPROJ_PAD, D, D, D, NPROJ_PAD / 256, 0};
            pg8::StaticOrder S; S.init(T, NPROJ_PAD, G, bid);
            pg8::EpiProj E{(bf16_t*)(ws + WS_PROJ), cx.out, i};
            pg8::gemm_phase<pg8::EpiProj, pg8::StaticOrder>(lds, g, S, E, cx.tid);
        } break;
        case K_A1:
            if (G == 256) {
                if (bid < 128) { if (ENB(3)) swa_unit(args, cx, lds, i, bid); if (ENB(4)) gla_local_unit(args, cx, lds, i, bid); }
                else { const int q = bid - 128; if (ENB(3)) { swa_unit(args, cx, lds, i, 128 + 2 * q); swa_unit(args, cx, lds, i, 128 + 2 * q + 1); }
                       if (ENB(4)) { gla_local_unit(args, cx, lds, i, 128 + 2 * q); gla_local_unit(args, cx, lds, i, 128 + 2 * q + 1); } }
            } else { for (int u = bid; u < 768; u += G) { if (u < 384) { if (ENB(3)) swa_unit(args, cx, lds, i, u); } else { if (ENB(4)) gla_local_unit(args, cx, lds, i, u - 384); } } }
            break;
        case K_A2:
            if (G == 256) {
                if (bid < 128) { if (ENB(5)) gla_out_unit(args, cx, lds, i, 256 + bid); }
                else { for (int q = 0; q < 2; ++q) if (ENB(5)) gla_out_unit(args, cx, lds, i, (bid - 128) + 128 * q); }
            } else { for (int u = bid; u < 384; u += G) if (ENB(5)) gla_out_unit(args, cx, lds, i, u); }
            break;
        case K_MID: if (ENB(7)) mla_mid(args, cx, i); break;
        case K_UQKV: if (ENB(8)) {
            for (int s = 0; s < 2; ++s) {
                pg8::Gemm g;
                if (s == 0) g = pg8::Gemm{(const bf16_t*)(ws + WS_CQ), (const bf16_t*)(ws + WS_WUQ) + (size_t)i * 1536 * 384, T, 1536, 384, 384, 384, 6, 0};
                else        g = pg8::Gemm{(const bf16_t*)(ws + WS_CKV), (const bf16_t*)(ws + WS_WUKV) + (size_t)i * 2048 * 256, T + 1024, 2048, 256, 256, 256, 8, 0};
                pg8::StaticOrder S; S.init(g.M, g.N, G, (s == 0 || G != 256) ? bid : ((bid + 144) & 255));
                pg8::EpiBf16<0> E{s == 0 ? (bf16_t*)(ws + WS_Q) : (bf16_t*)(ws + WS_KVX), g.N};
                pg8::gemm_phase<pg8::EpiBf16<0>, pg8::StaticOrder>(lds, g, S, E, cx.tid);
            }
        } break;
        case K_MLA: if (ENB(9)) {
            if (G == 256) {
                const int xcd = bid & 7, slot = bid >> 3, id = xcd * 4 + (slot >> 3);
                mla_unit(args, cx, lds, id * 8 + (slot & 7));
                mla_unit(args, cx, lds, 256 + 2 * bid);
                mla_unit(args, cx, lds, 256 + 2 * bid + 1);
            } else { for (int u = bid; u < 768; u += G) mla_unit(args, cx, lds, u); }
        } break;
        case K_DOWN: case K_OUTP: case K_FF2: if (ENB(10)) {
            pg8::Gemm g; pg8::EpiF32 E;
            if (kind == K_DOWN) {
                g = pg8::Gemm{(const bf16_t*)(ws + WS_H), (const bf16_t*)(ws + WS_WDOWN) + (size_t)i * NDOWN_PAD * D, T, 2 * NDOWN_PAD, D / 2, D, D / 2, NDOWN_PAD / 256, D / 2};
                E = pg8::EpiF32{(float*)(ws + WS_OUT), NDOWN_PAD, NDOWN_PAD / 256, DOWN_SPLIT};
            } else if (kind == K_OUTP) {
                const bf16_t* Wt = (l & 1) ? (const bf16_t*)(ws + WS_WO) + (size_t)i * D * D : (const bf16_t*)(ws + WS_WOUT) + (size_t)i * D * D;
                g = pg8::Gemm{(const bf16_t*)(ws + WS_MIX), Wt, T, 2 * D, D / 2, D, D / 2, 4, D / 2};
                E = pg8::EpiF32{(float*)(ws + WS_OUT), D, 4, OUT_SPLIT};
            } else {
                g = pg8::Gemm{(const bf16_t*)(ws + WS_U), (const bf16_t*)(ws + WS_WFF2) + (size_t)l * FF * D, T, 2 * D, FF / 2, FF, FF / 2, 4, FF / 2};
                E = pg8::EpiF32{(float*)(ws + WS_OUT), D, 4, OUT_SPLIT};
            }
            pg8::StaticOrder S; S.init(g.M, g.N, G, bid);
            pg8::gemm_phase<pg8::EpiF32, pg8::StaticOrder>(lds, g, S, E, cx.tid);
        } break;
        case K_FF1: if (ENB(12)) {
            pg8::Gemm g{(const bf16_t*)(ws + WS_H), (const bf16_t*)(ws + WS_WFF1) + (size_t)l * FF * D, T, FF, D, D, D, FF / 256, 0};
            pg8::StaticOrder S; S.init(T, FF, G, bid);
            pg8::EpiBf16<1> E{(bf16_t*)(ws + WS_U), FF};
            pg8::gemm_phase<pg8::EpiBf16<1>, pg8::StaticOrder>(lds, g, S, E, cx.tid);
        } break;
        case K_POST1: if (ENB(11)) {
            const float* MODL = (const float*)(ws + WS_MOD) + (size_t)l * 3 * 6144; const float* gN = (args.in[12] + cx.z) + (size_t)l * 4 * D;
            post_rows(args, cx, l == 0, MODL + 2 * D, gN + D, true, gN + 2 * D, MODL + 3 * D, MODL + 4 * D, rep + 1 < reps);
        } break;
        case K_POST2: if (ENB(14)) {
            const float* MODL = (const float*)(ws + WS_MOD) + (size_t)l * 3 * 6144; const float* gN = (args.in[12] + cx.z) + (size_t)l * 4 * D;
            const float* MODN = MODL + 3 * 6144; const float* gNn = gN + 4 * D;
            post_rows(args, cx, false, MODL + 5 * D, gN + 3 * D, l < 3, gNn, MODN, MODN + D, rep + 1 < reps);
        } break;
        default: break;
        }
        }
        if (p + 1 < hi) { if (hi < 0) cg::this_grid().sync(); else { XcdBarrier xb; xb.bar = (unsigned*)(args.ws + WS_CTL); xb.x = xb_xcc_id(); xb.st = (volatile LAS unsigned*)(lds + LDS_BYTES - 64); int tidb; MY_TID(tidb); for (int br = 0; br < BAR_REPS; ++br) xcd_barrier(xb, tidb); } }
    }
}

extern "C" void kernel_launch(void* const* d_in, const int* in_sizes, int n_in, void* d_out, int out_size, void* d_ws, size_t ws_size, hipStream_t stream) {
    static int grid = 0;
    if (grid == 0) {
        int dev = 0, cus = 0, per_cu = 0;
        hipGetDevice(&dev);
        hipDeviceGetAttribute(&cus, hipDeviceAttributeMultiprocessorCount, dev);
        hipFuncSetAttribute((const void*)mega_fwd, hipFuncAttributeMaxDynamicSharedMemorySize, LDS_BYTES);
        hipOccupancyMaxActiveBlocksPerMultiprocessor(&per_cu, (const void*)mega_fwd, NTHREADS, LDS_BYTES);
        if (per_cu < 1) { fprintf(stderr, "kernel_launch: occupancy query says %d blocks per CU\n", per_cu); per_cu = 1; }
        (void)hipGetLastError();
        grid = cus;
        if (ws_size < 256 * MiB) fprintf(stderr, "kernel_launch: workspace too small (%zu)\n", ws_size);
    }
    (void)hipMemsetAsync((char*)d_ws + WS_CTL, 0, CTL_BYTES, stream);
    Args a{};
    for (int i = 0; i < 29; ++i) a.in[i] = (const float*)d_in[i];
    a.out = (float*)d_out; a.ws = (unsigned char*)d_ws;
#if MK_ONE_LAUNCH
    a.ph_lo = 0; a.ph_hi = N_PHASES;
    void* kargs[] = {&a};
    hipError_t e = hipLaunchCooperativeKernel((const void*)mega_fwd, dim3(grid), dim3(NTHREADS), kargs, LDS_BYTES, stream);
    if (e != hipSuccess) fprintf(stderr, "cooperative launch failed: %s (grid %d)\n", hipGetErrorString(e), grid);
#else
    for (int p = 0; p < N_PHASES; ++p) {
        a.ph_lo = p; a.ph_hi = p + 1;
        hipLaunchKernelGGL(mega_fwd, dim3(grid), dim3(NTHREADS), LDS_BYTES, stream, a);
    }
#endif
}
```

Before: 1.516 ms.

## Store split-K output partials as bf16 and batch rows in norm and MLA-mid passes

The split-K output-projection and FF2 GEMMs now write their two partial sums as bf16 instead of fp32, and the post-norm pass reads and sums those bf16 partials. This halves that intermediate traffic but rounds the partials before the residual add. The pre/post norm passes load gains and modulation vectors once per row block. mla_mid is restructured to handle three rows per wave with separate context-copy rows. GLA units prefetch their K/V/Q/gate rows before the gate computation, and the K_A2 unit assignment across blocks is reshuffled.

```diff
diff --git a/kernel.hip b/kernel.hip
--- a/kernel.hip
+++ b/kernel.hip
@@ -116,6 +116,23 @@
                         const int b = row >> 8, t = row & 255;
                         float* dst = outp + ((col < C_VB) ? (O_CK - C_KB) : (O_CV - C_VB)) + ((size_t)((b * 2 + li) * 256 + t)) * 128 + col;
                         *(f32x4*)dst = v0; *(f32x4*)(dst + 4) = v1; } } }
+    }
+};
+struct EpiSplitBf16 {
+    static constexpr bool PERM = true;
+    bf16_t* O; int ldc; int npn; size_t split_stride;
+    __device__ __forceinline__ void operator()(const f32x4 (&acc)[2][2][4][2], const Unit& u, int wr, int wc, int fr, int fq) const {
+        const int s = u.pn / npn, pn = u.pn - s * npn;
+        bf16_t* base = O + (size_t)s * split_stride;
+        const int row0 = u.pm * BM + wr * 64 + fr, col0 = pn * BM + wc * 32 + 8 * fq;
+#pragma unroll
+        for (int ai = 0; ai < 2; ++ai)
+#pragma unroll
+            for (int m = 0; m < 4; ++m) { __builtin_amdgcn_sched_barrier(0); bf16_t* rowp = base + (size_t)(row0 + ai * HALF + m * 16) * ldc + col0;
+#pragma unroll
+                for (int bj = 0; bj < 2; ++bj) { const f32x4 v0 = acc[ai][bj][m][0], v1 = acc[ai][bj][m][1];
+                    u32x4 w; w.x = cvt_pk_bf16(v0[0], v0[1]); w.y = cvt_pk_bf16(v0[2], v0[3]); w.z = cvt_pk_bf16(v1[0], v1[1]); w.w = cvt_pk_bf16(v1[2], v1[3]);
+                    *(u32x4*)(rowp + bj * HALF) = w; } }
     }
 };
 struct EpiF32 {
@@ -336,10 +353,13 @@
         f32x4 v[4]; float s = 0.f;
 #pragma unroll
         for (int j = 0; j < 4; ++j) { v[j] = *(const f32x4*)(xr + lane * 4 + 256 * j); s += v[j][0] * v[j][0] + v[j][1] * v[j][1] + v[j][2] * v[j][2] + v[j][3] * v[j][3]; }
+        f32x4 vg[4], vsh[4], vsc[4];
+#pragma unroll
+        for (int j = 0; j < 4; ++j) { const int c = lane * 4 + 256 * j; vg[j] = *(const f32x4*)(gA + c); vsh[j] = *(const f32x4*)(m + c); vsc[j] = *(const f32x4*)(m + D + c); }
         const float rstd = rsqrtf(wave_sum(s) * (1.f / D) + EPS);
 #pragma unroll
         for (int j = 0; j < 4; ++j) { const int c = lane * 4 + 256 * j;
-            const f32x4 g = *(const f32x4*)(gA + c), sh = *(const f32x4*)(m + c), scl = *(const f32x4*)(m + D + c);
+            const f32x4 g = vg[j], sh = vsh[j], scl = vsc[j];
             const f32x4 h = v[j] * rstd * g * (scl + 1.f) + sh;
             *(u32x2*)(H + (size_t)r * D + c) = (u32x2){pk2(h[0], h[1]), pk2(h[2], h[3])}; }
     }
@@ -349,18 +369,23 @@
                                           bool has_next, const float* gC, const float* shift_base, const float* scale_base, bool dry) {
     constexpr int RB = 3;
     const int lane = cx.tid & 63, gw = cx.bid * NWAVES + (cx.tid >> 6), NGW = cx.G * NWAVES;
-    const float* OUT = (const float*)(cx.ws + WS_OUT);
+    const bf16_t* OUT = (const bf16_t*)(cx.ws + WS_OUT);
     bf16_t* H = dry ? (bf16_t*)(cx.ws + WS_U + 24 * MiB) : (bf16_t*)(cx.ws + WS_H);
     float* xout = dry ? (float*)(cx.ws + WS_U) : cx.out;
     for (int rb = gw * RB; rb < T; rb += NGW * RB) {
         f32x4 o[RB][4], x[RB][4]; float s[RB], s2[RB]; size_t mg[RB];
+        const size_t mg0 = (size_t)mod_group(rb < T ? rb : T - 1) * 6144;
+        f32x4 vgB[4], vgt[4];
+#pragma unroll
+        for (int j = 0; j < 4; ++j) { const int c = lane * 4 + 256 * j; vgB[j] = *(const f32x4*)(gB + c); vgt[j] = *(const f32x4*)(gate_base + mg0 + c); }
 #pragma unroll
         for (int q = 0; q < RB; ++q) { const int r = (rb + q < T) ? rb + q : T - 1;
             const float* xr = x_from_input ? ((r < TP) ? (a.in[0] + cx.z) + (size_t)r * D : (a.in[1] + cx.z) + (size_t)(r - TP) * D) : cx.out + (size_t)r * D;
             mg[q] = (size_t)mod_group(r) * 6144;
 #pragma unroll
             for (int j = 0; j < 4; ++j) { const int c = lane * 4 + 256 * j;
-                o[q][j] = *(const f32x4*)(OUT + (size_t)r * D + c) + *(const f32x4*)(OUT + OUT_SPLIT + (size_t)r * D + c);
+                { const u32x2 p0 = *(const u32x2*)(OUT + (size_t)r * D + c), p1 = *(const u32x2*)(OUT + OUT_SPLIT + (size_t)r * D + c);
+                  o[q][j] = (f32x4){bflo(p0.x) + bflo(p1.x), bfhi(p0.x) + bfhi(p1.x), bflo(p0.y) + bflo(p1.y), bfhi(p0.y) + bfhi(p1.y)}; }
                 x[q][j] = *(const f32x4*)(xr + c); } }
 #pragma unroll
         for (int q = 0; q < RB; ++q) { float t = 0.f;
@@ -373,68 +398,94 @@
             for (int q = 0; q < RB; ++q) s[q] += __shfl_xor(s[q], off); }
 #pragma unroll
         for (int q = 0; q < RB; ++q) { const int r = rb + q; const float rstd = rsqrtf(s[q] * (1.f / D) + EPS); float t = 0.f;
+            const bool same = (mg[q] == mg0);
 #pragma unroll
             for (int j = 0; j < 4; ++j) { const int c = lane * 4 + 256 * j;
-                const f32x4 g = *(const f32x4*)(gB + c), gt = *(const f32x4*)(gate_base + mg[q] + c);
-                x[q][j] = x[q][j] + gt * (o[q][j] * rstd * g);
+                const f32x4 gt = same ? vgt[j] : *(const f32x4*)(gate_base + mg[q] + c);
+                x[q][j] = x[q][j] + gt * (o[q][j] * rstd * vgB[j]);
                 if (r < T) *(f32x4*)(xout + (size_t)r * D + c) = x[q][j];
                 t += x[q][j][0] * x[q][j][0] + x[q][j][1] * x[q][j][1] + x[q][j][2] * x[q][j][2] + x[q][j][3] * x[q][j][3]; }
             s2[q] = t; }
         if (has_next) {
+            f32x4 vgC[4], vsh[4], vsc[4];
+#pragma unroll
+            for (int j = 0; j < 4; ++j) { const int c = lane * 4 + 256 * j; vgC[j] = *(const f32x4*)(gC + c); vsh[j] = *(const f32x4*)(shift_base + mg0 + c); vsc[j] = *(const f32x4*)(scale_base + mg0 + c); }
 #pragma unroll
             for (int off = 1; off < 64; off <<= 1) {
 #pragma unroll
                 for (int q = 0; q < RB; ++q) s2[q] += __shfl_xor(s2[q], off); }
 #pragma unroll
             for (int q = 0; q < RB; ++q) { const int r = rb + q; const float rstd2 = rsqrtf(s2[q] * (1.f / D) + EPS);
+                const bool same = (mg[q] == mg0);
 #pragma unroll
                 for (int j = 0; j < 4; ++j) { const int c = lane * 4 + 256 * j;
-                    const f32x4 g = *(const f32x4*)(gC + c), sh = *(const f32x4*)(shift_base + mg[q] + c), scl = *(const f32x4*)(scale_base + mg[q] + c);
-                    const f32x4 h = x[q][j] * rstd2 * g * (scl + 1.f) + sh;
+                    const f32x4 sh = same ? vsh[j] : *(const f32x4*)(shift_base + mg[q] + c), scl = same ? vsc[j] : *(const f32x4*)(scale_base + mg[q] + c);
+                    const f32x4 h = x[q][j] * rstd2 * vgC[j] * (scl + 1.f) + sh;
                     if (r < T) *(u32x2*)(H + (size_t)r * D + c) = (u32x2){pk2(h[0], h[1]), pk2(h[2], h[3])}; } }
         }
     }
 }
 
 __device__ __forceinline__ void mla_mid(const Args& a, const Ctx& cx, int i) {
+    constexpr int RB = 3;
     const int lane = cx.tid & 63, gw = cx.bid * NWAVES + (cx.tid >> 6), NGW = cx.G * NWAVES;
     const float* DOWN = (const float*)(cx.ws + WS_OUT);
     bf16_t* CQ = (bf16_t*)(cx.ws + WS_CQ); bf16_t* CKV = (bf16_t*)(cx.ws + WS_CKV); bf16_t* KR = (bf16_t*)(cx.ws + WS_KR);
     const float* gq = (a.in[24] + cx.z) + (size_t)i * 384; const float* gkv = (a.in[25] + cx.z) + (size_t)i * 256;
     const f32x2* tab32 = (const f32x2*)(cx.ws + WS_TAB) + 64 * 16;
-    for (int r = gw; r < T + 1024; r += NGW) {
-        if (r < T) {
-            const float* dr = DOWN + (size_t)r * NDOWN_PAD;
-            float q[6]; float s = 0.f;
-#pragma unroll
-            for (int j = 0; j < 6; ++j) { q[j] = dr[lane + 64 * j] + dr[DOWN_SPLIT + lane + 64 * j]; s += q[j] * q[j]; }
-            const float rq = rsqrtf(wave_sum(s) * (1.f / 384.f) + EPS);
-#pragma unroll
-            for (int j = 0; j < 6; ++j) CQ[(size_t)r * 384 + lane + 64 * j] = (bf16_t)f2bf(q[j] * rq * gq[lane + 64 * j]);
-            float kv[4]; s = 0.f;
-#pragma unroll
-            for (int j = 0; j < 4; ++j) { kv[j] = dr[384 + lane + 64 * j] + dr[DOWN_SPLIT + 384 + lane + 64 * j]; s += kv[j] * kv[j]; }
-            const float rk = rsqrtf(wave_sum(s) * (1.f / 256.f) + EPS);
-#pragma unroll
-            for (int j = 0; j < 4; ++j) { const float v = kv[j] * rk * gkv[lane + 64 * j]; CKV[(size_t)r * 256 + lane + 64 * j] = (bf16_t)f2bf(v);
+    for (int r = T + gw; r < T + 1024; r += NGW) {
+        const int rr = r - T, b = rr >> 9, j = rr & 511;
+        const float* src = (a.in[6] + cx.z) + ((size_t)((b * 2 + i) * 512 + j)) * 256;
+        float v[4];
+#pragma unroll
+        for (int q = 0; q < 4; ++q) v[q] = src[lane + 64 * q];
+        const float kr = (lane < 32) ? (a.in[7] + cx.z)[((size_t)((b * 2 + i) * 512 + j)) * 32 + lane] : 0.f;
+#pragma unroll
+        for (int q = 0; q < 4; ++q) CKV[(size_t)r * 256 + lane + 64 * q] = (bf16_t)f2bf(v[q]);
+        if (lane < 32) KR[(size_t)r * 32 + lane] = (bf16_t)f2bf(kr);
+    }
+    for (int rb = gw * RB; rb < T; rb += NGW * RB) {
+        float q[RB][6], kv[RB][4], kr[RB], ot[RB], sq[RB], sk[RB], vq[6], vk[4];
+#pragma unroll
+        for (int j = 0; j < 6; ++j) vq[j] = gq[lane + 64 * j];
+#pragma unroll
+        for (int j = 0; j < 4; ++j) vk[j] = gkv[lane + 64 * j];
+#pragma unroll
+        for (int u = 0; u < RB; ++u) { const int r = (rb + u < T) ? rb + u : T - 1; const float* dr = DOWN + (size_t)r * NDOWN_PAD;
+#pragma unroll
+            for (int j = 0; j < 6; ++j) q[u][j] = dr[lane + 64 * j] + dr[DOWN_SPLIT + lane + 64 * j];
+#pragma unroll
+            for (int j = 0; j < 4; ++j) kv[u][j] = dr[384 + lane + 64 * j] + dr[DOWN_SPLIT + 384 + lane + 64 * j];
+            kr[u] = dr[640 + (lane & 31)] + dr[DOWN_SPLIT + 640 + (lane & 31)];
+            ot[u] = dr[640 + ((lane & 31) ^ 8)] + dr[DOWN_SPLIT + 640 + ((lane & 31) ^ 8)]; }
+#pragma unroll
+        for (int u = 0; u < RB; ++u) { float s = 0.f, t = 0.f;
+#pragma unroll
+            for (int j = 0; j < 6; ++j) s += q[u][j] * q[u][j];
+#pragma unroll
+            for (int j = 0; j < 4; ++j) t += kv[u][j] * kv[u][j];
+            sq[u] = s; sk[u] = t; }
+#pragma unroll
+        for (int off = 1; off < 64; off <<= 1) {
+#pragma unroll
+            for (int u = 0; u < RB; ++u) { sq[u] += __shfl_xor(sq[u], off); sk[u] += __shfl_xor(sk[u], off); } }
+#pragma unroll
+        for (int u = 0; u < RB; ++u) { const int r = rb + u; if (r >= T) continue;
+            const float rq = rsqrtf(sq[u] * (1.f / 384.f) + EPS), rk = rsqrtf(sk[u] * (1.f / 256.f) + EPS);
+#pragma unroll
+            for (int j = 0; j < 6; ++j) CQ[(size_t)r * 384 + lane + 64 * j] = (bf16_t)f2bf(q[u][j] * rq * vq[j]);
+#pragma unroll
+            for (int j = 0; j < 4; ++j) { const float v = kv[u][j] * rk * vk[j]; CKV[(size_t)r * 256 + lane + 64 * j] = (bf16_t)f2bf(v);
                 if (r < TP) { const int b = r >> 8, t = r & 255; cx.out[O_CKV + ((size_t)((b * 2 + i) * 256 + t)) * 256 + lane + 64 * j] = v; } }
             if (lane < 32) {
-                const float kr = dr[640 + lane] + dr[DOWN_SPLIT + 640 + lane];
-                if (r < TP) { const int b = r >> 8, t = r & 255; cx.out[O_CKR + ((size_t)((b * 2 + i) * 256 + t)) * 32 + lane] = kr; KR[(size_t)r * 32 + lane] = (bf16_t)f2bf(kr); }
+                if (r < TP) { const int b = r >> 8, t = r & 255; cx.out[O_CKR + ((size_t)((b * 2 + i) * 256 + t)) * 32 + lane] = kr[u]; KR[(size_t)r * 32 + lane] = (bf16_t)f2bf(kr[u]); }
                 else {
                     const int t = (r - TP) & 1023, half = lane >> 4, p = (lane >> 3) & 1, f = lane & 7, pos = half ? (t & 63) : (t >> 6);
-                    const float other = dr[640 + (lane ^ 8)] + dr[DOWN_SPLIT + 640 + (lane ^ 8)];
                     const f32x2 cs = tab32[pos * 8 + f];
-                    const float v = p ? (other * cs[1] + kr * cs[0]) : (kr * cs[0] - other * cs[1]);
+                    const float v = p ? (ot[u] * cs[1] + kr[u] * cs[0]) : (kr[u] * cs[0] - ot[u] * cs[1]);
                     KR[(size_t)r * 32 + lane] = (bf16_t)f2bf(v);
                 }
             }
-        } else {
-            const int rr = r - T, b = rr >> 9, j = rr & 511;
-            const float* src = (a.in[6] + cx.z) + ((size_t)((b * 2 + i) * 512 + j)) * 256;
-#pragma unroll
-            for (int q = 0; q < 4; ++q) CKV[(size_t)r * 256 + lane + 64 * q] = (bf16_t)f2bf(src[lane + 64 * q]);
-            if (lane < 32) KR[(size_t)r * 32 + lane] = (bf16_t)f2bf((a.in[7] + cx.z)[((size_t)((b * 2 + i) * 512 + j)) * 32 + lane]);
         }
     }
 }
@@ -644,12 +695,16 @@
     __syncthreads();
 }
 
-__device__ __forceinline__ void gla_load_vt(const bf16_t* PROJ, LAS unsigned char* lds, int tok0, int h, const int tid) {
+__device__ __forceinline__ void gla_vt_load(const bf16_t* PROJ, int tok0, int h, const int tid, u32x4 (&v)[2]) {
+    const int s = tid & 63, e0 = (tid >> 6) * 16;
+    const bf16_t* src = PROJ + (size_t)(tok0 + s) * NPROJ_PAD + C_VA + h * 128 + e0;
+    v[0] = *(const u32x4*)src; v[1] = *(const u32x4*)(src + 8);
+}
+__device__ __forceinline__ void gla_vt_store(LAS unsigned char* lds, const int tid, const u32x4 (&vv)[2]) {
     const int s = tid & 63, e0 = (tid >> 6) * 16;
     LAS bf16_t* VT = (LAS bf16_t*)(lds + GL_VT);
-    const bf16_t* src = PROJ + (size_t)(tok0 + s) * NPROJ_PAD + C_VA + h * 128 + e0;
-#pragma unroll
-    for (int q = 0; q < 2; ++q) { const u32x4 v = *(const u32x4*)(src + q * 8); LAS bf16_t* dst = VT + (e0 + q * 8) * 72 + s;
+#pragma unroll
+    for (int q = 0; q < 2; ++q) { const u32x4 v = vv[q]; LAS bf16_t* dst = VT + (e0 + q * 8) * 72 + s;
         dst[0 * 72] = (bf16_t)(v.x & 0xffff); dst[1 * 72] = (bf16_t)(v.x >> 16); dst[2 * 72] = (bf16_t)(v.y & 0xffff); dst[3 * 72] = (bf16_t)(v.y >> 16);
         dst[4 * 72] = (bf16_t)(v.z & 0xffff); dst[5 * 72] = (bf16_t)(v.z >> 16); dst[6 * 72] = (bf16_t)(v.w & 0xffff); dst[7 * 72] = (bf16_t)(v.w >> 16); }
 }
@@ -658,18 +713,20 @@
     const int cg_ = u >> 2, h = u & 3, tok0 = cg_ * 64, tid = cx.tid, lane = tid & 63, w = tid >> 6, fr = lane & 15, fq = lane >> 4;
     const bf16_t* PROJ = (const bf16_t*)(cx.ws + WS_PROJ);
     float* LOC = (float*)(cx.ws + WS_LOC); float* DEC = (float*)(cx.ws + WS_DEC);
+    u32x4 vpre[2]; gla_vt_load(PROJ, tok0, h, tid, vpre);
+    const u32x4 kpre = *(const u32x4*)(PROJ + (size_t)(tok0 + (tid >> 3)) * NPROJ_PAD + C_KA + h * 64 + (tid & 7) * 8);
     __syncthreads();
     gla_gates(a, cx, lds, i, tok0, h);
     LAS float* Gf = (LAS float*)(lds + GL_G); LAS float* Gb = Gf + 4096;
     LAS bf16_t* KTf = (LAS bf16_t*)(lds + GL_KF); LAS bf16_t* KTb = (LAS bf16_t*)(lds + GL_KB);
     LAS bf16_t* VT = (LAS bf16_t*)(lds + GL_VT);
-    { const int s = tid >> 3, d0 = (tid & 7) * 8; const u32x4 kv = *(const u32x4*)(PROJ + (size_t)(tok0 + s) * NPROJ_PAD + C_KA + h * 64 + d0);
+    { const int s = tid >> 3, d0 = (tid & 7) * 8; const u32x4 kv = kpre;
       float k[8]; unpack8(kv, k);
 #pragma unroll
       for (int e = 0; e < 8; ++e) { const int d = d0 + e;
           KTf[d * 72 + s] = (bf16_t)f2bf(k[e] * __expf(Gf[63 * 64 + d] - Gf[s * 64 + d]));
           KTb[d * 72 + s] = (bf16_t)f2bf(k[e] * __expf(Gb[d] - Gb[s * 64 + d])); } }
-    gla_load_vt(PROJ, lds, tok0, h, tid);
+    gla_vt_store(lds, tid, vpre);
     if (tid < 128) { const int dir = tid >> 6, d = tid & 63; DEC[((size_t)(dir * 96 + cg_) * 4 + h) * 64 + d] = __expf(dir ? Gb[d] : Gf[63 * 64 + d]); }
     __syncthreads();
     const int dir = w >> 2, dtile = w & 3;
@@ -690,6 +747,11 @@
     const int cg_ = u >> 2, h = u & 3, tok0 = cg_ * 64, tid = cx.tid, lane = tid & 63, w = tid >> 6, fr = lane & 15, fq = lane >> 4;
     const bf16_t* PROJ = (const bf16_t*)(cx.ws + WS_PROJ); bf16_t* MIX = (bf16_t*)(cx.ws + WS_MIX);
     const float* LOC = (const float*)(cx.ws + WS_LOC); const float* DEC = (const float*)(cx.ws + WS_DEC);
+    u32x4 vpre[2]; gla_vt_load(PROJ, tok0, h, tid, vpre);
+    const u32x4 qpre = *(const u32x4*)(PROJ + (size_t)(tok0 + (tid >> 3)) * NPROJ_PAD + C_QA + h * 64 + (tid & 7) * 8);
+    const u32x4 kpre = *(const u32x4*)(PROJ + (size_t)(tok0 + (tid >> 3)) * NPROJ_PAD + C_KA + h * 64 + (tid & 7) * 8);
+    const bf16_t* gpp = PROJ + (size_t)(tok0 + (tid >> 3)) * NPROJ_PAD + C_GA + h * 128 + (tid & 7) * 16;
+    const u32x4 gpre0 = *(const u32x4*)gpp, gpre1 = *(const u32x4*)(gpp + 8);
     __syncthreads();
     gla_gates(a, cx, lds, i, tok0, h);
     LAS float* Gf = (LAS float*)(lds + GL_G); LAS float* Gb = Gf + 4096;
@@ -728,8 +790,7 @@
     }
     {
         const int t = tid >> 3, d0 = (tid & 7) * 8;
-        const u32x4 qv = *(const u32x4*)(PROJ + (size_t)(tok0 + t) * NPROJ_PAD + C_QA + h * 64 + d0);
-        const u32x4 kv = *(const u32x4*)(PROJ + (size_t)(tok0 + t) * NPROJ_PAD + C_KA + h * 64 + d0);
+        const u32x4 qv = qpre, kv = kpre;
         float q[8], k[8], o1[8], o2[8], o3[8], o4[8]; unpack8(qv, q); unpack8(kv, k);
 #pragma unroll
         for (int e = 0; e < 8; ++e) { const float gf = Gf[t * 64 + d0 + e], gb = Gb[t * 64 + d0 + e];
@@ -739,7 +800,7 @@
         *(LAS u32x4*)((LAS bf16_t*)(lds + GL_QB) + t * 72 + d0) = pack8(o3);
         *(LAS u32x4*)((LAS bf16_t*)(lds + GL_KB) + t * 72 + d0) = pack8(o4);
     }
-    gla_load_vt(PROJ, lds, tok0, h, tid);
+    gla_vt_store(lds, tid, vpre);
     __syncthreads();
     {
         const int dir = w >> 2, tt = w & 3;
@@ -788,9 +849,8 @@
         for (int e = 0; e < 16; ++e) { o[e] = OS[t * 128 + e0 + e]; ss += o[e] * o[e]; }
         ss += __shfl_xor(ss, 1); ss += __shfl_xor(ss, 2); ss += __shfl_xor(ss, 4);
         const float rstd = rsqrtf(ss * (1.f / 128.f) + EPS);
-        const bf16_t* gp = PROJ + (size_t)(tok0 + t) * NPROJ_PAD + C_GA + h * 128 + e0;
         const float* gg = (a.in[20] + cx.z) + i * 128 + e0;
-        float gt[16]; unpack8(*(const u32x4*)gp, gt); unpack8(*(const u32x4*)(gp + 8), gt + 8);
+        float gt[16]; unpack8(gpre0, gt); unpack8(gpre1, gt + 8);
 #pragma unroll
         for (int e = 0; e < 16; ++e) o[e] = o[e] * rstd * gg[e] * silu_f(gt[e]);
         bf16_t* op = MIX + (size_t)(tok0 + t) * D + h * 128 + e0;
@@ -921,8 +981,8 @@
             break;
         case K_A2:
             if (G == 256) {
-                if (bid < 128) { if (ENB(5)) gla_out_unit(args, cx, lds, i, 256 + bid); }
-                else { for (int q = 0; q < 2; ++q) if (ENB(5)) gla_out_unit(args, cx, lds, i, (bid - 128) + 128 * q); }
+                if (bid < 128) { if (ENB(5)) { gla_out_unit(args, cx, lds, i, 256 + bid); gla_out_unit(args, cx, lds, i, bid); } }
+                else { if (ENB(5)) gla_out_unit(args, cx, lds, i, bid); }
             } else { for (int u = bid; u < 384; u += G) if (ENB(5)) gla_out_unit(args, cx, lds, i, u); }
             break;
         case K_MID: if (ENB(7)) mla_mid(args, cx, i); break;
@@ -944,21 +1004,23 @@
                 mla_unit(args, cx, lds, 256 + 2 * bid + 1);
             } else { for (int u = bid; u < 768; u += G) mla_unit(args, cx, lds, u); }
         } break;
-        case K_DOWN: case K_OUTP: case K_FF2: if (ENB(10)) {
-            pg8::Gemm g; pg8::EpiF32 E;
-            if (kind == K_DOWN) {
-                g = pg8::Gemm{(const bf16_t*)(ws + WS_H), (const bf16_t*)(ws + WS_WDOWN) + (size_t)i * NDOWN_PAD * D, T, 2 * NDOWN_PAD, D / 2, D, D / 2, NDOWN_PAD / 256, D / 2};
-                E = pg8::EpiF32{(float*)(ws + WS_OUT), NDOWN_PAD, NDOWN_PAD / 256, DOWN_SPLIT};
-            } else if (kind == K_OUTP) {
+        case K_DOWN: if (ENB(10)) {
+            pg8::Gemm g{(const bf16_t*)(ws + WS_H), (const bf16_t*)(ws + WS_WDOWN) + (size_t)i * NDOWN_PAD * D, T, 2 * NDOWN_PAD, D / 2, D, D / 2, NDOWN_PAD / 256, D / 2};
+            pg8::EpiF32 E{(float*)(ws + WS_OUT), NDOWN_PAD, NDOWN_PAD / 256, DOWN_SPLIT};
+            pg8::StaticOrder S; S.init(g.M, g.N, G, bid);
+            pg8::gemm_phase<pg8::EpiF32, pg8::StaticOrder>(lds, g, S, E, cx.tid);
+        } break;
+        case K_OUTP: case K_FF2: if (ENB(10)) {
+            pg8::Gemm g;
+            if (kind == K_OUTP) {
                 const bf16_t* Wt = (l & 1) ? (const bf16_t*)(ws + WS_WO) + (size_t)i * D * D : (const bf16_t*)(ws + WS_WOUT) + (size_t)i * D * D;
                 g = pg8::Gemm{(const bf16_t*)(ws + WS_MIX), Wt, T, 2 * D, D / 2, D, D / 2, 4, D / 2};
-                E = pg8::EpiF32{(float*)(ws + WS_OUT), D, 4, OUT_SPLIT};
             } else {
                 g = pg8::Gemm{(const bf16_t*)(ws + WS_U), (const bf16_t*)(ws + WS_WFF2) + (size_t)l * FF * D, T, 2 * D, FF / 2, FF, FF / 2, 4, FF / 2};
-                E = pg8::EpiF32{(float*)(ws + WS_OUT), D, 4, OUT_SPLIT};
             }
+            pg8::EpiSplitBf16 E{(bf16_t*)(ws + WS_OUT), D, 4, OUT_SPLIT};
             pg8::StaticOrder S; S.init(g.M, g.N, G, bid);
-            pg8::gemm_phase<pg8::EpiF32, pg8::StaticOrder>(lds, g, S, E, cx.tid);
+            pg8::gemm_phase<pg8::EpiSplitBf16, pg8::StaticOrder>(lds, g, S, E, cx.tid);
         } break;
         case K_FF1: if (ENB(12)) {
             pg8::Gemm g{(const bf16_t*)(ws + WS_H), (const bf16_t*)(ws + WS_WFF1) + (size_t)l * FF * D, T, FF, D, D, D, FF / 256, 0};
```

Measured after the change: 1.468 ms. 1.03x faster.
